# Kernel tuning notes

Hardware: AMD Instinct MI355X
Metric: run time of the kernel (lower is better)

The kernel has to match this reference:

```python
"""One inference step of a hybrid bidirectional RWKV-7 / Hyena diffusion backbone (DEPTH post-norm layers).

Each layer: adaLN modulation -> ONE combined input projection whose columns are split between
an RWKV-7 head group (16 heads x 64, bidirectional delta-rule scans) and a Hyena order-2 group
(1024 channels, centred FFT long convolutions) -> concat -> ONE output projection -> DeepNorm
post-LayerNorm; then a squared-ReLU MLP with adaLN modulation -> DeepNorm post-LayerNorm.
Context tokens are modulated by c_ctx and read only context tokens; latent tokens carry a grid
(row = t // GRID_W, col = t % GRID_W) and their RWKV scans start from the cached per-direction
final context states.

Inputs:
  x_prompt   (BATCH, SEQ, D_MODEL)        context tokens of new requests (group i)
  x_sample   (DEC_BATCH, DEC_SEQ, D_MODEL) noisy latent tokens (group ii)
  c          (DEC_BATCH, D_MODEL)          conditioning vectors of group ii
  state_rwkv (DEC_BATCH, DEPTH, 2, N_HEADS, HEAD_DIM, HEAD_DIM) cached final context RWKV states
             (axis 2: 0 = forward scan, 1 = backward scan) for PAST_LEN context tokens
  c_ctx      (D_MODEL,) learned context modulation vector, then per-layer weights.
Output tuple (y_prompt, y_sample, new_state_rwkv):
  y_prompt       (BATCH, SEQ, D_MODEL)
  y_sample       (DEC_BATCH, DEC_SEQ, D_MODEL)
  new_state_rwkv (BATCH, DEPTH, 2, N_HEADS, HEAD_DIM, HEAD_DIM)
"""
import math
import jax, jax.numpy as jnp
from jax import lax

D_MODEL = 2048
BATCH = 16
SEQ = 256
DEPTH = 2
DEC_BATCH = 4
DEC_SEQ = 1024

GRID_W = 64
D_MIX = D_MODEL
D_RWKV = D_MIX // 2
D_HYENA = D_MIX - D_RWKV
HEAD_DIM = 64
N_HEADS = D_RWKV // HEAD_DIM
LORA_W = 64
LORA_A = 64
LORA_G = 160
D_FF = 4 * D_MODEL
FILT_BANDS = 16
FILT_EMB = 1 + 2 * FILT_BANDS
FILT_HIDDEN = 64
HYENA_ORDER = 2
N_DIR = 2
N_CONV = 3 * D_RWKV + 3 * D_HYENA
D_IN = N_CONV + LORA_W + LORA_A + LORA_G
ALPHA = (2 * DEPTH) ** 0.25
BETA = (8 * DEPTH) ** -0.25
LN_EPS = 1e-5
GN_EPS = 64e-5
FILT_TARGET = 1e-2
FAST_DECAY_PCT = 0.3
SLOW_DECAY_PCT = 1.5
DECAY_SCALE = math.exp(-0.5)


def layer_norm(x, g=None, b=None, eps=LN_EPS):
    xf = x.astype(jnp.float32)
    mu = jnp.mean(xf, axis=-1, keepdims=True)
    var = jnp.mean(jnp.square(xf - mu), axis=-1, keepdims=True)
    y = (xf - mu) * lax.rsqrt(var + eps)
    if g is not None:
        y = y * g.astype(jnp.float32) + b.astype(jnp.float32)
    return y.astype(x.dtype)


def short_conv(u, w, on_grid):
    """Centred depthwise conv. u (B, L, C), w (3, 3, C).
    Latent tokens: 3x3 conv over the (ROWS, GRID_W) grid; context: width-3 1D conv with the centre row."""
    bsz, seq, ch = u.shape
    if on_grid:
        rows = seq // GRID_W
        y = lax.conv_general_dilated(
            u.reshape(bsz, rows, GRID_W, ch), w[:, :, None, :].astype(u.dtype),
            window_strides=(1, 1), padding='SAME',
            dimension_numbers=('NHWC', 'HWIO', 'NHWC'), feature_group_count=ch)
        return y.reshape(bsz, seq, ch)
    wr = w[1].astype(u.dtype)
    up = jnp.pad(u, ((0, 0), (1, 1), (0, 0)))
    return up[:, :-2] * wr[0] + up[:, 1:-1] * wr[1] + up[:, 2:] * wr[2]


def wkv_scan(s0, r, w, k, v, kk, iclr, reverse):
    """RWKV-7 delta-rule scan: S_t = S_{t-1}(diag(w_t) - kk_t^T (kk_t*a_t)) + v_t^T k_t, o_t = S_t r_t.
    s0 (B, H, N, N) [value, key]; others (B, L, H, N)."""
    b = kk * iclr

    def step(S, inp):
        r_t, w_t, k_t, v_t, kk_t, b_t = inp
        sa = jnp.einsum('bhvk,bhk->bhv', S, kk_t)
        S = S * w_t[:, :, None, :] - sa[..., None] * b_t[:, :, None, :] + v_t[..., None] * k_t[:, :, None, :]
        o_t = jnp.einsum('bhvk,bhk->bhv', S, r_t)
        return S, o_t

    xs = tuple(jnp.moveaxis(t, 1, 0) for t in (r, w, k, v, kk, b))
    S, o = lax.scan(step, s0, xs, reverse=reverse)
    return S, jnp.moveaxis(o, 0, 1)


def rwkv_mixer(r, k, v, xw, xa, xg, p, s0):
    """Bidirectional RWKV-7 time mixing. r,k,v (B, L, D_RWKV) f32; s0 (B, 2, H, N, N)."""
    bsz, seq, _ = r.shape

    def heads(t):
        return t.reshape(bsz, seq, N_HEADS, HEAD_DIM)

    kk = heads(k * p['k_k'].astype(jnp.float32))
    kk = kk * lax.rsqrt(jnp.sum(kk * kk, axis=-1, keepdims=True) + 1e-12)
    g = jax.nn.sigmoid(xg) @ p['g_up'].astype(jnp.float32)
    rh, vh = heads(r), heads(v)
    r_k = p['r_k'].astype(jnp.float32)
    outs, states, bonus = [], [], []
    for d in range(N_DIR):
        logw = -DECAY_SCALE * jax.nn.sigmoid(p['w0'][d].astype(jnp.float32) + jnp.tanh(xw) @ p['w_up'][d].astype(jnp.float32))
        iclr = jax.nn.sigmoid(p['a0'][d].astype(jnp.float32) + xa @ p['a_up'][d].astype(jnp.float32))
        kd = heads(k * (1.0 + (iclr - 1.0) * p['k_a'].astype(jnp.float32)))
        S, o = wkv_scan(s0[:, d].astype(jnp.float32), rh, heads(jnp.exp(logw)), kd, vh, kk, heads(iclr), reverse=(d == 1))
        outs.append(o)
        states.append(S)
        bonus.append(jnp.sum(rh * kd * r_k, axis=-1, keepdims=True) * vh)
    o = outs[0] + outs[1]
    mu = jnp.mean(o, axis=-1, keepdims=True)
    var = jnp.mean(jnp.square(o - mu), axis=-1, keepdims=True)
    o = ((o - mu) * lax.rsqrt(var + GN_EPS)).reshape(bsz, seq, D_RWKV)
    o = o * p['ln_g'].astype(jnp.float32) + p['ln_b'].astype(jnp.float32)
    o = (o + (bonus[0] + bonus[1]).reshape(bsz, seq, D_RWKV)) * g
    return o, jnp.stack(states, axis=1)


def hyena_filters(seq, p):
    """Implicit filters from positions 0..seq-1: (seq, HYENA_ORDER, N_DIR, D_HYENA)."""
    t = jnp.linspace(0.0, 1.0, seq, dtype=jnp.float32)[:, None]
    w = (2.0 * math.pi / seq) * jnp.arange(seq, dtype=jnp.float32)[:, None]
    f = jnp.linspace(1e-4, FILT_BANDS - 1, FILT_BANDS, dtype=jnp.float32)[None, :]
    z = jnp.concatenate([t, jnp.cos(f * w), -jnp.sin(f * w)], axis=-1)
    freq = p['filt_freq'].astype(jnp.float32)
    h = jnp.sin(freq[0] * (z @ p['filt_w1'].astype(jnp.float32) + p['filt_b1'].astype(jnp.float32)))
    h = jnp.sin(freq[1] * (h @ p['filt_w2'].astype(jnp.float32) + p['filt_b2'].astype(jnp.float32)))
    h = (h @ p['filt_w3'].astype(jnp.float32)).reshape(seq, HYENA_ORDER, N_DIR, D_HYENA)
    max_decay = math.log(FILT_TARGET) / FAST_DECAY_PCT
    min_decay = math.log(FILT_TARGET) / SLOW_DECAY_PCT
    deltas = jnp.abs(jnp.linspace(min_decay, max_decay, D_HYENA, dtype=jnp.float32))
    h = h * jnp.exp(-t * deltas)[:, None, None, :]
    return h / jnp.sum(jnp.abs(h), axis=(0, 2), keepdims=True)


def fft_long_conv(u, h_f, h_b, bias):
    """Centred long conv: y_t = sum_{s<=t} h_f[t-s] u_s + sum_{s>t} h_b[s-t] u_s + bias*u_t. u (B, L, C)."""
    seq, ch = h_f.shape
    k2 = jnp.concatenate([h_f, jnp.zeros((1, ch), jnp.float32), h_b[1:][::-1]], axis=0)
    y = jnp.fft.irfft(jnp.fft.rfft(u, n=2 * seq, axis=1) * jnp.fft.rfft(k2, axis=0)[None], n=2 * seq, axis=1)[:, :seq]
    return y + u * bias


def hyena_mixer(v, x1, x2, p):
    """Order-2 Hyena: z = x1 * (h1 * v), y = x2 * (h2 * z). Inputs (B, L, D_HYENA) f32."""
    h = hyena_filters(v.shape[1], p)
    bias = p['hyena_bias'].astype(jnp.float32)
    z = x1 * fft_long_conv(v, h[:, 0, 0], h[:, 0, 1], bias[0])
    return x2 * fft_long_conv(z, h[:, 1, 0], h[:, 1, 1], bias[1])


def trunk_layer(x, cond, p, s0, on_grid):
    """x (B, L, D); cond (B or 1, D); s0 (B, 2, H, N, N) initial RWKV states."""
    mod = (jax.nn.silu(cond) @ p['w_ada'] + p['b_ada'])[:, None, :]
    sh1, sc1, g1, sh2, sc2, g2 = jnp.split(mod, 6, axis=-1)
    h = layer_norm(x) * (1.0 + sc1) + sh1
    proj = h @ p['w_in']
    cv = short_conv(proj[..., :N_CONV], p['conv_w'], on_grid).astype(jnp.float32)
    r = cv[..., 0:D_RWKV]
    k = cv[..., D_RWKV:2 * D_RWKV]
    v = cv[..., 2 * D_RWKV:3 * D_RWKV]
    o3 = 3 * D_RWKV
    hv = cv[..., o3:o3 + D_HYENA]
    hx1 = cv[..., o3 + D_HYENA:o3 + 2 * D_HYENA]
    hx2 = cv[..., o3 + 2 * D_HYENA:o3 + 3 * D_HYENA]
    lo = proj[..., N_CONV:].astype(jnp.float32)
    xw = lo[..., :LORA_W]
    xa = lo[..., LORA_W:LORA_W + LORA_A]
    xg = lo[..., LORA_W + LORA_A:]
    a_out, S = rwkv_mixer(r, k, v, xw, xa, xg, p, s0)
    b_out = hyena_mixer(hv, hx1, hx2, p)
    mix = jnp.concatenate([a_out, b_out], axis=-1).astype(x.dtype) @ p['w_out']
    x = layer_norm(ALPHA * x + g1 * mix, p['ln1_g'], p['ln1_b'])
    h = layer_norm(x) * (1.0 + sc2) + sh2
    ff = jnp.square(jax.nn.relu(h @ p['mlp_w1'])) @ p['mlp_w2']
    x = layer_norm(ALPHA * x + g2 * ff, p['ln2_g'], p['ln2_b'])
    return x, S


def setup_inputs(seed: int = 0) -> dict:
    key = jax.random.key(seed)
    ks = jax.random.split(key, 40)

    def nrm(i, shape, scale):
        return scale * jax.random.normal(ks[i], shape, jnp.float32)

    col_scale = jnp.ones((D_IN,), jnp.float32)
    col_scale = col_scale.at[2 * D_RWKV:3 * D_RWKV].set(BETA).at[3 * D_RWKV:3 * D_RWKV + D_HYENA].set(BETA)
    w_in = nrm(7, (DEPTH, D_MODEL, D_IN), D_MODEL ** -0.5) * col_scale
    conv_w = nrm(8, (DEPTH, 3, 3, N_CONV), 0.2).at[:, 1, 1, :].add(1.0)
    return {
        'x_prompt': nrm(0, (BATCH, SEQ, D_MODEL), 1.0),
        'x_sample': nrm(1, (DEC_BATCH, DEC_SEQ, D_MODEL), 1.0),
        'c': nrm(2, (DEC_BATCH, D_MODEL), 1.0),
        'state_rwkv': nrm(3, (DEC_BATCH, DEPTH, N_DIR, N_HEADS, HEAD_DIM, HEAD_DIM), 0.3),
        'c_ctx': nrm(4, (D_MODEL,), 1.0),
        'w_ada': nrm(5, (DEPTH, D_MODEL, 6 * D_MODEL), 0.5 * D_MODEL ** -0.5),
        'b_ada': nrm(6, (DEPTH, 6 * D_MODEL), 0.02),
        'w_in': w_in,
        'conv_w': conv_w,
        'lora_w_up': nrm(9, (DEPTH, N_DIR, LORA_W, D_RWKV), 0.1),
        'lora_w0': nrm(10, (DEPTH, N_DIR, D_RWKV), 1.0),
        'lora_a_up': nrm(11, (DEPTH, N_DIR, LORA_A, D_RWKV), 0.5 * LORA_A ** -0.5),
        'lora_a0': nrm(12, (DEPTH, N_DIR, D_RWKV), 0.5),
        'lora_g_up': nrm(13, (DEPTH, LORA_G, D_RWKV), LORA_G ** -0.5),
        'rwkv_k_k': 0.85 + nrm(14, (DEPTH, D_RWKV), 0.1),
        'rwkv_k_a': 1.0 + nrm(15, (DEPTH, D_RWKV), 0.1),
        'rwkv_r_k': nrm(16, (DEPTH, N_HEADS, HEAD_DIM), 0.1),
        'rwkv_ln_g': 1.0 + nrm(17, (DEPTH, D_RWKV), 0.1),
        'rwkv_ln_b': nrm(18, (DEPTH, D_RWKV), 0.02),
        'filt_w1': nrm(19, (DEPTH, FILT_EMB, FILT_HIDDEN), FILT_EMB ** -0.5),
        'filt_b1': nrm(20, (DEPTH, FILT_HIDDEN), 0.1),
        'filt_w2': nrm(21, (DEPTH, FILT_HIDDEN, FILT_HIDDEN), FILT_HIDDEN ** -0.5),
        'filt_b2': nrm(22, (DEPTH, FILT_HIDDEN), 0.1),
        'filt_w3': nrm(23, (DEPTH, FILT_HIDDEN, HYENA_ORDER * N_DIR * D_HYENA), FILT_HIDDEN ** -0.5),
        'filt_freq': 1.0 + nrm(24, (DEPTH, 2, FILT_HIDDEN), 0.1),
        'hyena_bias': nrm(25, (DEPTH, HYENA_ORDER, D_HYENA), 0.5),
        'w_out': nrm(26, (DEPTH, D_MIX, D_MODEL), BETA * D_MIX ** -0.5),
        'ln1_g': 1.0 + nrm(27, (DEPTH, D_MODEL), 0.1),
        'ln1_b': nrm(28, (DEPTH, D_MODEL), 0.02),
        'ln2_g': 1.0 + nrm(29, (DEPTH, D_MODEL), 0.1),
        'ln2_b': nrm(30, (DEPTH, D_MODEL), 0.02),
        'mlp_w1': nrm(31, (DEPTH, D_MODEL, D_FF), D_MODEL ** -0.5),
        'mlp_w2': nrm(32, (DEPTH, D_FF, D_MODEL), BETA * D_FF ** -0.5),
    }


def reference(x_prompt, x_sample, c, state_rwkv, c_ctx, w_ada, b_ada, w_in, conv_w,
              lora_w_up, lora_w0, lora_a_up, lora_a0, lora_g_up, rwkv_k_k, rwkv_k_a, rwkv_r_k,
              rwkv_ln_g, rwkv_ln_b, filt_w1, filt_b1, filt_w2, filt_b2, filt_w3, filt_freq,
              hyena_bias, w_out, ln1_g, ln1_b, ln2_g, ln2_b, mlp_w1, mlp_w2):
    xp, xs = x_prompt, x_sample
    n_ctx_req = x_prompt.shape[0]
    ctx_states = []
    for i in range(DEPTH):
        p = {
            'w_ada': w_ada[i], 'b_ada': b_ada[i], 'w_in': w_in[i], 'conv_w': conv_w[i],
            'w_up': lora_w_up[i], 'w0': lora_w0[i], 'a_up': lora_a_up[i], 'a0': lora_a0[i],
            'g_up': lora_g_up[i], 'k_k': rwkv_k_k[i], 'k_a': rwkv_k_a[i], 'r_k': rwkv_r_k[i],
            'ln_g': rwkv_ln_g[i], 'ln_b': rwkv_ln_b[i],
            'filt_w1': filt_w1[i], 'filt_b1': filt_b1[i], 'filt_w2': filt_w2[i], 'filt_b2': filt_b2[i],
            'filt_w3': filt_w3[i], 'filt_freq': filt_freq[i], 'hyena_bias': hyena_bias[i],
            'w_out': w_out[i], 'ln1_g': ln1_g[i], 'ln1_b': ln1_b[i], 'ln2_g': ln2_g[i], 'ln2_b': ln2_b[i],
            'mlp_w1': mlp_w1[i], 'mlp_w2': mlp_w2[i],
        }
        s_zero = jnp.zeros((n_ctx_req, N_DIR, N_HEADS, HEAD_DIM, HEAD_DIM), jnp.float32)
        xp, s_ctx = trunk_layer(xp, c_ctx[None, :], p, s_zero, on_grid=False)
        ctx_states.append(s_ctx)
        xs, _ = trunk_layer(xs, c, p, state_rwkv[:, i], on_grid=True)
    new_state_rwkv = jnp.stack(ctx_states, axis=1).astype(x_prompt.dtype)
    return (xp, xs, new_state_rwkv)
```

## Files before the change

kernel.hip:

```cpp
#include <hip/hip_runtime.h>
#include <hip/hip_cooperative_groups.h>
#include <cstdio>
#include <cstdint>
namespace cg = cooperative_groups;

namespace pg8 {
#define PG8_LAS __attribute__((address_space(3)))
typedef unsigned short bf16_t;
typedef short bf16x8 __attribute__((ext_vector_type(8)));
typedef float f32x4 __attribute__((ext_vector_type(4)));
typedef unsigned u32x4 __attribute__((ext_vector_type(4)));
constexpr int BM = 256, BK = 64, HALF = 128, HTB = HALF * BK * 2  , STAGE_BYTES = 8 * HTB, NXCD = 8, WGM = 8;

__host__ __device__ __forceinline__ int lds_byte(int r, int c) { const int st = (r >> 4) * 2 + (c >> 5), rr = r & 15, cc = c & 31, ob = rr * 64 + cc * 2; return st * 1024 + (ob ^ (((ob >> 9) & 1) << 5)); }
__host__ __device__ __forceinline__ void stage_rc(int b, int& R, int& C) { const int st = b / 1024, sb = b % 1024, swz = sb ^ (((sb >> 9) & 1) << 5); R = (st >> 1) * 16 + swz / 64; C = (st & 1) * 32 + (swz % 64) / 2; }
__host__ __device__ __forceinline__ int perm32(int rho) { const int n = rho >> 4, i = rho & 15; return 8 * (i >> 2) + 4 * n + (i & 3); }

struct Unit { int pm, pn; };
struct Gemm { const bf16_t* A; const bf16_t* Bt; int M, N, K; };

struct StaticOrder {
    int nM, nN, nwg, G, c;
    __host__ __device__ void init(int M, int N, int G_, int c_) { nM = M / BM; nN = N / BM; nwg = nM * nN; G = G_; c = c_; }
    __host__ __device__ bool next(int i, Unit& u) const {
        const long L = (long)i * G + c; if (L >= nwg) return false;
        int wgid = (int)L; { const int q = nwg / NXCD, r = nwg % NXCD, xcd = wgid % NXCD, off = wgid / NXCD; wgid = (xcd < r ? xcd * (q + 1) : r * (q + 1) + (xcd - r) * q) + off; }
        const int nig = WGM * nN, gid = wgid / nig, fm = gid * WGM, gsz = (nM - fm) < WGM ? (nM - fm) : WGM;
        u.pm = fm + ((wgid % nig) % gsz); u.pn = (wgid % nig) / gsz; return true;
    }
    __device__ __forceinline__ void a_ready(const Unit&) const {}
    __device__ __forceinline__ void done(const Unit&) const {}
};

typedef __bf16 bf16x2v __attribute__((ext_vector_type(2)));
typedef float f32x2v __attribute__((ext_vector_type(2)));
__device__ __forceinline__ unsigned cvt_pk_bf16(float lo, float hi) { const f32x2v v = {lo, hi}; const bf16x2v b = __builtin_convertvector(v, bf16x2v); return __builtin_bit_cast(unsigned, b); }
typedef float f32x2 __attribute__((ext_vector_type(2)));

__device__ __forceinline__ float sigm(float x) { return 1.f / (1.f + __expf(-x)); }
struct EpiProj {
    static constexpr bool PERM = false, AFTER_DRAIN = false;
    float* proj; bf16_t* lact;
    __device__ __forceinline__ void operator()(const f32x4 (&acc)[2][2][4][2], const Unit& u, int wr, int wc, int fr, int fq) const {
        const int row0 = u.pm * BM + wr * 64 + fr, col0 = u.pn * BM + wc * 32 + 4 * fq;
        if (u.pn < 24) {
#pragma unroll
            for (int ai = 0; ai < 2; ++ai)
#pragma unroll
                for (int m = 0; m < 4; ++m) { float* rowp = proj + (size_t)(row0 + ai * HALF + m * 16) * 6144 + col0;
#pragma unroll
                    for (int bj = 0; bj < 2; ++bj)
#pragma unroll
                        for (int n = 0; n < 2; ++n) *(f32x4*)(rowp + bj * HALF + n * 16) = acc[ai][bj][m][n]; }
        } else {
#pragma unroll
            for (int ai = 0; ai < 2; ++ai)
#pragma unroll
                for (int m = 0; m < 4; ++m) { bf16_t* rowp = lact + (size_t)(row0 + ai * HALF + m * 16) * 384;
#pragma unroll
                    for (int bj = 0; bj < 2; ++bj)
#pragma unroll
                        for (int n = 0; n < 2; ++n) {
                            const int cl = col0 - 6144 + bj * HALF + n * 16;
                            if (cl < 384) {
                                f32x4 v = acc[ai][bj][m][n];
                                if (cl < 64) { v[0] = tanhf(v[0]); v[1] = tanhf(v[1]); v[2] = tanhf(v[2]); v[3] = tanhf(v[3]); }
                                else if (cl < 128) { }
                                else if (cl < 288) { v[0] = sigm(v[0]); v[1] = sigm(v[1]); v[2] = sigm(v[2]); v[3] = sigm(v[3]); }
                                else { v = (f32x4){0.f, 0.f, 0.f, 0.f}; }
                                uint2 w; w.x = cvt_pk_bf16(v[0], v[1]); w.y = cvt_pk_bf16(v[2], v[3]);
                                *(uint2*)(rowp + cl) = w;
                            }
                        } }
        }
    }
};
struct EpiLora {
    static constexpr bool PERM = false, AFTER_DRAIN = false;
    float* arr0; size_t arr_stride;
    const float* w0; const float* a0;
    __device__ __forceinline__ void operator()(const f32x4 (&acc)[2][2][4][2], const Unit& u, int wr, int wc, int fr, int fq) const {
        const int which = u.pn >> 2;
        const int row0 = u.pm * BM + wr * 64 + fr, col0 = (u.pn & 3) * BM + wc * 32 + 4 * fq;
        float* base = arr0 + (size_t)which * arr_stride;
        const float* bptr = which < 2 ? w0 + which * 1024 : a0 + ((which - 2) & 1) * 1024;
        const float bsc = which < 4 ? 1.f : 0.f;
#pragma unroll
        for (int ai = 0; ai < 2; ++ai)
#pragma unroll
            for (int m = 0; m < 4; ++m) { float* rowp = base + (size_t)(row0 + ai * HALF + m * 16) * 1024 + col0;
#pragma unroll
                for (int bj = 0; bj < 2; ++bj)
#pragma unroll
                    for (int n = 0; n < 2; ++n) {
                        const f32x4 bvv = *(const f32x4*)(bptr + col0 + bj * HALF + n * 16);
                        f32x4 v = acc[ai][bj][m][n] + bvv * bsc;
#pragma unroll
                        for (int e = 0; e < 4; ++e) { const float sg = sigm(v[e]); const float ex = __expf(-0.6065306597126334f * sg); v[e] = which < 2 ? ex : (which < 4 ? sg : v[e]); }
                        *(f32x4*)(rowp + bj * HALF + n * 16) = v;
                    } }
    }
};
struct EpiRes {
    static constexpr bool PERM = false, AFTER_DRAIN = false;
    float* X; const float* gate;
    float alpha;
    __device__ __forceinline__ void operator()(const f32x4 (&acc)[2][2][4][2], const Unit& u, int wr, int wc, int fr, int fq) const {
        const int row0 = u.pm * BM + wr * 64 + fr, col0 = u.pn * BM + wc * 32 + 4 * fq;
        const int bidx = u.pm < 16 ? 0 : 1 + ((u.pm - 16) >> 2);
        const float* gp = gate + (size_t)bidx * 12288 + col0;
        f32x4 gv[2][2];
#pragma unroll
        for (int bj = 0; bj < 2; ++bj)
#pragma unroll
            for (int n = 0; n < 2; ++n) gv[bj][n] = *(const f32x4*)(gp + bj * HALF + n * 16);
#pragma unroll
        for (int ai = 0; ai < 2; ++ai)
#pragma unroll
            for (int m = 0; m < 4; ++m) { float* rowp = X + (size_t)(row0 + ai * HALF + m * 16) * 2048 + col0;
#pragma unroll
                for (int bj = 0; bj < 2; ++bj)
#pragma unroll
                    for (int n = 0; n < 2; ++n) {
                        f32x4* p = (f32x4*)(rowp + bj * HALF + n * 16);
                        const f32x4 xv = *p;
                        *p = xv * alpha + gv[bj][n] * acc[ai][bj][m][n];
                    } }
    }
};
struct EpiRelu2 {
    static constexpr bool PERM = true, AFTER_DRAIN = false;
    bf16_t* O; int ldc;
    __device__ __forceinline__ void operator()(const f32x4 (&acc)[2][2][4][2], const Unit& u, int wr, int wc, int fr, int fq) const {
        const int row0 = u.pm * BM + wr * 64 + fr, col0 = u.pn * BM + wc * 32 + 8 * fq;
#pragma unroll
        for (int ai = 0; ai < 2; ++ai)
#pragma unroll
            for (int m = 0; m < 4; ++m) { bf16_t* rowp = O + (size_t)(row0 + ai * HALF + m * 16) * ldc + col0;
#pragma unroll
                for (int bj = 0; bj < 2; ++bj) { f32x4 v0 = acc[ai][bj][m][0], v1 = acc[ai][bj][m][1];
#pragma unroll
                    for (int e = 0; e < 4; ++e) { const float a = fmaxf(v0[e], 0.f), b = fmaxf(v1[e], 0.f); v0[e] = a * a; v1[e] = b * b; }
                    u32x4 w; w.x = cvt_pk_bf16(v0[0], v0[1]); w.y = cvt_pk_bf16(v0[2], v0[3]); w.z = cvt_pk_bf16(v1[0], v1[1]); w.w = cvt_pk_bf16(v1[2], v1[3]);
                    *(u32x4*)(rowp + bj * HALF) = w; } }
    }
};

template <class Epi, class Sched, bool ALIGN_EPI = false, bool SP2 = false>
__device__ __forceinline__ void gemm_phase(PG8_LAS unsigned char* lds, const Gemm g, const Sched& S, const Epi& E) {
    int tid = threadIdx.x; asm volatile("" : "+v"(tid)); const int wid = __builtin_amdgcn_readfirstlane(tid >> 6), lane = tid & 63, wr = wid >> 2, wc = wid & 3, fr = lane & 15, fq = lane >> 4;
    const int K = g.K, nt = K / BK;
    unsigned voffA[2], voffB[2];
#pragma unroll
    for (int i = 0; i < 2; ++i) { int R, C; stage_rc(tid * 16 + i * 8192, R, C); const int Rb = Epi::PERM ? ((R & ~31) + perm32(R & 31)) : R;
        voffA[i] = (unsigned)(R * K + C) * 2u; voffB[i] = (unsigned)(Rb * K + C) * 2u; }
    const size_t kstep = (size_t)(BK * 2);
    const size_t hstep = (size_t)HALF * K * 2;
    const size_t tstep = 2 * hstep;
    const unsigned ldsw = (unsigned)wid * 1024u;
    const int aoff = lds_byte(wr * 64 + fr, fq * 8), boff = lds_byte(wc * 32 + fr, fq * 8);
#define PG8_SA(b, h) (((b) * 2 + (h)) * HTB)
#define PG8_SB(b, h) ((4 + (b) * 2 + (h)) * HTB)
#define PG8_STAGE(bufoff, gbase, voff) do { _Pragma("unroll") for (int _i = 0; _i < 2; ++_i) \
        __builtin_amdgcn_global_load_lds((const unsigned*)((const char*)(gbase) + (voff)[_i]), (PG8_LAS unsigned*)(lds + (bufoff) + ldsw + _i * 8192), 16, 0, 0); } while (0)
#define PG8_LDA(dst, b, h) do { _Pragma("unroll") for (int m = 0; m < 4; ++m) _Pragma("unroll") for (int k = 0; k < 2; ++k) dst[m][k] = *(const PG8_LAS bf16x8*)(lds + PG8_SA(b, h) + aoff + m * 2048 + k * 1024); } while (0)
#define PG8_LDB(dst, b, h) do { _Pragma("unroll") for (int n = 0; n < 2; ++n) _Pragma("unroll") for (int k = 0; k < 2; ++k) dst[n][k] = *(const PG8_LAS bf16x8*)(lds + PG8_SB(b, h) + boff + n * 2048 + k * 1024); } while (0)
#define PG8_MMA(ai, bj, At, Bt) do { __builtin_amdgcn_s_setprio(1); _Pragma("unroll") for (int m = 0; m < 4; ++m) _Pragma("unroll") for (int n = 0; n < 2; ++n) _Pragma("unroll") for (int k = 0; k < 2; ++k) \
        acc[ai][bj][m][n] = __builtin_amdgcn_mfma_f32_16x16x32_bf16(Bt[n][k], At[m][k], acc[ai][bj][m][n], 0, 0, 0); __builtin_amdgcn_s_setprio(0); } while (0)
#define PG8_WAIT_V(n) asm volatile("s_waitcnt vmcnt(" #n ")" ::: "memory")
#define PG8_WAIT_L(n) asm volatile("s_waitcnt lgkmcnt(" #n ")" ::: "memory")
#define PG8_BAR __builtin_amdgcn_s_barrier()
#define PG8_SCHED __builtin_amdgcn_sched_barrier(0)
    Unit cur, nxt; int ui = 0;
    if (!S.next(0, cur)) return;
    f32x4 acc[2][2][4][2];
#pragma unroll
    for (int a = 0; a < 2; ++a)
#pragma unroll
        for (int b = 0; b < 2; ++b)
#pragma unroll
            for (int m = 0; m < 4; ++m)
#pragma unroll
                for (int n = 0; n < 2; ++n) acc[a][b][m][n] = (f32x4){0.f, 0.f, 0.f, 0.f};
    bf16x8 At[4][2], B0[2][2], B1[2][2];
    const char* cA = (const char*)g.A + (size_t)cur.pm * tstep; const char* cB = (const char*)g.Bt + (size_t)cur.pn * tstep;
    S.a_ready(cur);
    if constexpr (SP2) {
        PG8_STAGE(PG8_SB(0, 0), cB, voffB); PG8_STAGE(PG8_SB(0, 1), cB + hstep, voffB); PG8_STAGE(PG8_SA(0, 0), cA, voffA); PG8_STAGE(PG8_SA(0, 1), cA + hstep, voffA);
        if (wr == 1) PG8_BAR;
        PG8_WAIT_V(2); PG8_BAR;
        PG8_STAGE(PG8_SB(1, 0), cB + kstep, voffB); PG8_STAGE(PG8_SA(1, 0), cA + kstep, voffA); PG8_STAGE(PG8_SB(1, 1), cB + hstep + kstep, voffB);
        PG8_WAIT_V(6); PG8_BAR;
    } else {
        PG8_STAGE(PG8_SB(0, 0), cB, voffB); PG8_STAGE(PG8_SA(0, 0), cA, voffA); PG8_STAGE(PG8_SB(0, 1), cB + hstep, voffB); PG8_STAGE(PG8_SA(0, 1), cA + hstep, voffA);
        if (wr == 1) PG8_BAR;
        PG8_WAIT_V(4); PG8_BAR;
        PG8_STAGE(PG8_SB(1, 0), cB + kstep, voffB); PG8_STAGE(PG8_SA(1, 0), cA + kstep, voffA); PG8_STAGE(PG8_SB(1, 1), cB + hstep + kstep, voffB);
        PG8_WAIT_V(6); PG8_BAR;
    }
    for (;;) {
        const bool has_next = S.next(ui + 1, nxt);
        const char* nA = has_next ? (const char*)g.A + (size_t)nxt.pm * tstep : cA; const char* nB = has_next ? (const char*)g.Bt + (size_t)nxt.pn * tstep : cB;
        for (int t = 0; t < nt; t += 2) {
            const bool last = (t == nt - 2);
            const char* a1 = cA + (size_t)(t + 1) * kstep;
            const char* a2 = last ? nA : cA + (size_t)(t + 2) * kstep; const char* b2 = last ? nB : cB + (size_t)(t + 2) * kstep;
            const char* a3 = a2 + kstep; const char* b3 = b2 + kstep;
            if (last && has_next) S.a_ready(nxt);
            if constexpr (SP2) {
            PG8_LDB(B0, 0, 0); PG8_LDB(B1, 0, 1); PG8_SCHED; PG8_LDA(At, 0, 0); PG8_STAGE(PG8_SA(1, 1), a1 + hstep, voffA);
            PG8_WAIT_V(8); PG8_WAIT_L(0); PG8_BAR; PG8_MMA(0, 0, At, B0); PG8_MMA(0, 1, At, B1); PG8_BAR; PG8_SCHED;
            PG8_LDA(At, 0, 1); PG8_STAGE(PG8_SB(0, 0), b2, voffB); PG8_STAGE(PG8_SB(0, 1), b2 + hstep, voffB); PG8_STAGE(PG8_SA(0, 0), a2, voffA);
            PG8_WAIT_V(8); PG8_WAIT_L(0); PG8_BAR; PG8_MMA(1, 0, At, B0); PG8_MMA(1, 1, At, B1); PG8_BAR; PG8_SCHED;
            PG8_LDB(B0, 1, 0); PG8_LDB(B1, 1, 1); PG8_SCHED; PG8_LDA(At, 1, 0); PG8_STAGE(PG8_SA(0, 1), a2 + hstep, voffA);
            PG8_WAIT_V(8); PG8_WAIT_L(0); PG8_BAR; PG8_MMA(0, 0, At, B0); PG8_MMA(0, 1, At, B1); PG8_BAR; PG8_SCHED;
            PG8_LDA(At, 1, 1); PG8_STAGE(PG8_SB(1, 0), b3, voffB); PG8_STAGE(PG8_SB(1, 1), b3 + hstep, voffB); PG8_STAGE(PG8_SA(1, 0), a3, voffA);
            PG8_WAIT_V(8); PG8_WAIT_L(0); PG8_BAR; PG8_MMA(1, 0, At, B0); PG8_MMA(1, 1, At, B1); PG8_BAR; PG8_SCHED;
            } else {
            PG8_LDB(B0, 0, 0); PG8_SCHED; PG8_LDA(At, 0, 0); PG8_STAGE(PG8_SA(1, 1), a1 + hstep, voffA);
            PG8_WAIT_L(8); PG8_BAR; PG8_WAIT_L(0); PG8_MMA(0, 0, At, B0); PG8_BAR; PG8_SCHED;
            PG8_LDB(B1, 0, 1); PG8_STAGE(PG8_SB(0, 0), b2, voffB);
            PG8_BAR; PG8_WAIT_L(0); PG8_MMA(0, 1, At, B1); PG8_BAR;
            PG8_LDA(At, 0, 1); PG8_STAGE(PG8_SA(0, 0), a2, voffA);
            PG8_BAR; PG8_WAIT_L(0); PG8_MMA(1, 0, At, B0); PG8_BAR; PG8_SCHED;
            PG8_STAGE(PG8_SB(0, 1), b2 + hstep, voffB);
            PG8_WAIT_V(6); PG8_BAR; PG8_MMA(1, 1, At, B1); PG8_BAR;
            PG8_LDB(B0, 1, 0); PG8_SCHED; PG8_LDA(At, 1, 0); PG8_STAGE(PG8_SA(0, 1), a2 + hstep, voffA);
            PG8_WAIT_L(8); PG8_BAR; PG8_WAIT_L(0); PG8_MMA(0, 0, At, B0); PG8_BAR; PG8_SCHED;
            PG8_LDB(B1, 1, 1); PG8_STAGE(PG8_SB(1, 0), b3, voffB);
            PG8_BAR; PG8_WAIT_L(0); PG8_MMA(0, 1, At, B1); PG8_BAR;
            PG8_LDA(At, 1, 1); PG8_STAGE(PG8_SA(1, 0), a3, voffA);
            PG8_BAR; PG8_WAIT_L(0); PG8_MMA(1, 0, At, B0); PG8_BAR; PG8_SCHED;
            PG8_STAGE(PG8_SB(1, 1), b3 + hstep, voffB);
            PG8_WAIT_V(6); PG8_BAR; PG8_MMA(1, 1, At, B1); PG8_BAR;
            }
        }
        if constexpr (ALIGN_EPI) { if (wr == 0) PG8_BAR; }
        if constexpr (!Epi::AFTER_DRAIN) { int fr2 = fr, fq2 = fq; asm volatile("" : "+v"(fr2), "+v"(fq2)); E(acc, cur, wr, wc, fr2, fq2); S.done(cur); }
        if (!has_next) break;
#pragma unroll
        for (int a = 0; a < 2; ++a)
#pragma unroll
            for (int b = 0; b < 2; ++b)
#pragma unroll
                for (int m = 0; m < 4; ++m)
#pragma unroll
                    for (int n = 0; n < 2; ++n) acc[a][b][m][n] = (f32x4){0.f, 0.f, 0.f, 0.f};
        cur = nxt; cA = nA; cB = nB; ++ui;
        if constexpr (ALIGN_EPI) { if (wr == 1) PG8_BAR; }
    }
    PG8_WAIT_V(0);
    if constexpr (!ALIGN_EPI) { if (wr == 0) PG8_BAR; }
    PG8_BAR;
    if constexpr (Epi::AFTER_DRAIN) { E.fused(acc, cur, wr, wc, fr, fq, lds, wid, lane); S.done(cur); }
#undef PG8_SA
#undef PG8_SB
#undef PG8_STAGE
#undef PG8_LDA
#undef PG8_LDB
#undef PG8_MMA
#undef PG8_WAIT_V
#undef PG8_WAIT_L
#undef PG8_BAR
#undef PG8_SCHED
}
}

using f4 = pg8::f32x4;
typedef unsigned short bf16_t;
constexpr int NT = 512;
constexpr int M = 8192, D = 2048, DR = 1024, NPAD = 6656, DFF = 8192, KL = 384, NL = 5120;
constexpr int DEPTH = 2;
constexpr float ALPHA = 1.4142135623730951f;
constexpr float LN_EPS = 1e-5f, GN_EPS = 64e-5f;
constexpr int LDS_BYTES = 147456;

constexpr size_t al256(size_t x) { return (x + 255) & ~(size_t)255; }
constexpr size_t FILT_CTX_PER = (size_t)2 * 1024 * 528, FILT_LAT_PER = (size_t)2 * 1024 * 2064;
constexpr size_t WS_MOD = 16384;
constexpr size_t WS_FH2 = al256(WS_MOD + (size_t)2 * 5 * 12288 * 4);
constexpr size_t WS_FILT = al256(WS_FH2 + (size_t)2 * 1280 * 64 * 4);
constexpr size_t WS_WIN = al256(WS_FILT + 2 * (FILT_CTX_PER + FILT_LAT_PER) * 4);
constexpr size_t WS_WOUT = WS_WIN + (size_t)NPAD * D * 2;
constexpr size_t WS_W1 = WS_WOUT + (size_t)D * D * 2;
constexpr size_t WS_W2 = WS_W1 + (size_t)DFF * D * 2;
constexpr size_t WS_WL = WS_W2 + (size_t)D * DFF * 2;
constexpr size_t WS_H = WS_WL + (size_t)NL * KL * 2;
constexpr size_t WS_MIX = WS_H + (size_t)M * D * 2;
constexpr size_t WS_LACT = WS_MIX + (size_t)M * D * 2;
constexpr size_t WS_PROJ = WS_LACT + (size_t)M * KL * 2;
constexpr size_t WS_RW = WS_PROJ + (size_t)M * 6144 * 4;
constexpr size_t WS_HT = WS_RW + (size_t)9 * M * 1024 * 4;
constexpr size_t WS_FILTB = WS_HT + (size_t)3 * 1024 * M * 2;
constexpr size_t FILTB_CTX = (size_t)2 * 1024 * 520, FILTB_LAT = (size_t)2 * 1024 * 2056, FILTB_PER = FILTB_CTX + FILTB_LAT;
constexpr size_t WS_END = WS_FILTB + 2 * FILTB_PER * 2;
static_assert(WS_END <= (size_t)805306368, "workspace map too large");
constexpr size_t AS = (size_t)M * 1024;
constexpr size_t OUT_STATE = (size_t)16777216;

__device__ __forceinline__ int tid_l() { int t = threadIdx.x; asm volatile("" : "+v"(t)); return t; }
struct Params { const float* in[33]; float* out; unsigned char* ws; int ph_lo, ph_hi; };
typedef const __attribute__((address_space(4))) Params CParams;

__device__ __forceinline__ float wave_sum(float v) {
#pragma unroll
    for (int o = 1; o < 64; o <<= 1) v += __shfl_xor(v, o);
    return v;
}
typedef __bf16 bf16x2_t __attribute__((ext_vector_type(2)));
typedef float f32x2_t __attribute__((ext_vector_type(2)));
__device__ __forceinline__ unsigned pk2(float lo, float hi) { const f32x2_t v = {lo, hi}; const bf16x2_t b = __builtin_convertvector(v, bf16x2_t); return __builtin_bit_cast(unsigned, b); }
__device__ __forceinline__ bf16_t f2bf(float f) { unsigned u = __float_as_uint(f); u += 0x7FFFu + ((u >> 16) & 1u); return (bf16_t)(u >> 16); }
__device__ __forceinline__ float bf2f(unsigned short b) { return __uint_as_float(((unsigned)b) << 16); }
__device__ __forceinline__ float sigmf(float x) { return 1.f / (1.f + __expf(-x)); }

__device__ __forceinline__ void ph_mod(CParams& P, float* lds) {
    const int tid = tid_l();
    float* scond = lds;
    float* red = lds + 5 * 2048;
    const float* c = P.in[2]; const float* cctx = P.in[4];
    for (int i = tid; i < 5 * 2048; i += NT) { const int b = i >> 11, k = i & 2047; const float x = b == 0 ? cctx[k] : c[(b - 1) * 2048 + k]; scond[i] = x / (1.f + __expf(-x)); }
    __syncthreads();
    const float* w_ada = P.in[5]; const float* b_ada = P.in[6];
    float* mod = (float*)(P.ws + WS_MOD);
    const int kg = tid >> 5, c4 = tid & 31;
    for (int item = blockIdx.x; item < 192; item += gridDim.x) {
        const int l = item / 96, c0 = (item % 96) * 128;
        f4 acc[5];
#pragma unroll
        for (int b = 0; b < 5; ++b) acc[b] = (f4){0.f, 0.f, 0.f, 0.f};
        const float* wp = w_ada + ((size_t)l * 2048 + kg * 128) * 12288 + c0 + c4 * 4;
        const float* sc = scond + kg * 128;
#pragma unroll 8
        for (int k = 0; k < 128; ++k) {
            const f4 w = *(const f4*)(wp + (size_t)k * 12288);
#pragma unroll
            for (int b = 0; b < 5; ++b) acc[b] += w * sc[b * 2048 + k];
        }
#pragma unroll
        for (int b = 0; b < 5; ++b) *(f4*)(red + (kg * 5 + b) * 128 + c4 * 4) = acc[b];
        __syncthreads();
        for (int idx = tid; idx < 640; idx += NT) {
            const int b = idx >> 7, cc = idx & 127; float s = 0.f;
#pragma unroll
            for (int g = 0; g < 16; ++g) s += red[(g * 5 + b) * 128 + cc];
            mod[(size_t)(l * 5 + b) * 12288 + c0 + cc] = s + b_ada[(size_t)l * 12288 + c0 + cc];
        }
        __syncthreads();
    }
}

__device__ __forceinline__ void ph_filt_hidden(CParams& P) {
    const int lane = tid_l() & 63, wave = tid_l() >> 6;
    const int gw = blockIdx.x * 8 + wave, ngw = gridDim.x * 8;
    float* fh2 = (float*)(P.ws + WS_FH2);
    for (int it = gw; it < 2 * 1280; it += ngw) {
        const int l = it / 1280, q = it % 1280;
        const int seq = q < 256 ? 256 : 1024, p = q < 256 ? q : q - 256;
        const float t = (float)p / (float)(seq - 1);
        const float wang = (float)(6.283185307179586 / (double)seq) * (float)p;
        float z = 0.f;
        if (lane == 0) z = t;
        else if (lane <= 32) {
            const int fi = (lane - 1) & 15; const float st = (float)fi / 15.f; const float f = 1e-4f * (1.f - st) + 15.f * st;
            z = lane <= 16 ? cosf(f * wang) : -sinf(f * wang);
        }
        const float* w1 = P.in[19] + (size_t)l * 33 * 64; const float* b1 = P.in[20] + l * 64;
        const float* w2 = P.in[21] + (size_t)l * 64 * 64; const float* b2 = P.in[22] + l * 64;
        const float* fr = P.in[24] + l * 128;
        float a = b1[lane];
        for (int i = 0; i < 33; ++i) a += __shfl(z, i) * w1[i * 64 + lane];
        const float h1 = sinf(fr[lane] * a);
        float a2 = b2[lane];
        for (int i = 0; i < 64; ++i) a2 += __shfl(h1, i) * w2[i * 64 + lane];
        const float h2 = sinf(fr[64 + lane] * a2);
        fh2[((size_t)l * 1280 + q) * 64 + lane] = h2;
    }
}

__device__ __forceinline__ void transpose_item(const float* W, int K, int N, bf16_t* WT, float* scr, int item, int lane) {
    const int nblk = N / 32, kb = item / nblk, nb = item % nblk, k0 = 64 * kb, n0 = 32 * nb;
#pragma unroll 8
    for (int i = 0; i < 32; ++i) { const int kk = 2 * i + (lane >> 5); scr[kk * 33 + (lane & 31)] = W[(size_t)(k0 + kk) * N + n0 + (lane & 31)]; }
    asm volatile("s_waitcnt lgkmcnt(0)" ::: "memory");
    const int c = lane & 7;
#pragma unroll
    for (int j = 0; j < 4; ++j) { const int n = (lane >> 3) + 8 * j; const float* s = scr + (8 * c) * 33 + n;
        uint4 o; o.x = pk2(s[0 * 33], s[1 * 33]); o.y = pk2(s[2 * 33], s[3 * 33]); o.z = pk2(s[4 * 33], s[5 * 33]); o.w = pk2(s[6 * 33], s[7 * 33]);
        *(uint4*)(WT + (size_t)(n0 + n) * K + k0 + 8 * c) = o; }
    asm volatile("s_waitcnt lgkmcnt(0)" ::: "memory");
}
__device__ __forceinline__ void ph_convert(CParams& P, int l, float* lds) {
    const int lane = tid_l() & 63, wave = tid_l() >> 6;
    const int gw = blockIdx.x * 8 + wave, ngw = gridDim.x * 8;
    float* scr = lds + wave * (64 * 33);
    constexpr int I_IN = 32 * 201, I_OUT = 32 * 64, I_1 = 32 * 256, I_2 = 128 * 64;
    const float* w_in = P.in[7] + (size_t)l * 2048 * 6432; const float* w_out = P.in[26] + (size_t)l * 2048 * 2048;
    const float* w1 = P.in[31] + (size_t)l * 2048 * 8192; const float* w2 = P.in[32] + (size_t)l * 8192 * 2048;
    bf16_t* WIN = (bf16_t*)(P.ws + WS_WIN); bf16_t* WOUT = (bf16_t*)(P.ws + WS_WOUT); bf16_t* W1 = (bf16_t*)(P.ws + WS_W1); bf16_t* W2 = (bf16_t*)(P.ws + WS_W2);
    for (int it = gw; it < I_IN + I_OUT + I_1 + I_2; it += ngw) {
        int r = it;
        if (r < I_IN) { transpose_item(w_in, 2048, 6432, WIN, scr, r, lane); continue; } r -= I_IN;
        if (r < I_OUT) { transpose_item(w_out, 2048, 2048, WOUT, scr, r, lane); continue; } r -= I_OUT;
        if (r < I_1) { transpose_item(w1, 2048, 8192, W1, scr, r, lane); continue; } r -= I_1;
        transpose_item(w2, 8192, 2048, W2, scr, r, lane);
    }
    { uint4* z = (uint4*)(WIN + (size_t)6432 * 2048); const int n16 = 224 * 2048 * 2 / 16;
      for (int i = blockIdx.x * NT + tid_l(); i < n16; i += gridDim.x * NT) z[i] = make_uint4(0, 0, 0, 0); }
    { bf16_t* WL = (bf16_t*)(P.ws + WS_WL);
      const float* wup = P.in[9] + (size_t)l * 2 * 64 * 1024; const float* aup = P.in[11] + (size_t)l * 2 * 64 * 1024; const float* gup = P.in[13] + (size_t)l * 160 * 1024;
      for (int i = blockIdx.x * NT + tid_l(); i < NL * KL; i += gridDim.x * NT) {
          const int n = i / KL, k = i % KL; const int which = n >> 10, c = n & 1023; float v = 0.f;
          if (which < 2) { if (k < 64) v = wup[((size_t)which * 64 + k) * 1024 + c]; }
          else if (which < 4) { if (k >= 64 && k < 128) v = aup[((size_t)(which - 2) * 64 + (k - 64)) * 1024 + c]; }
          else { if (k >= 128 && k < 288) v = gup[(size_t)(k - 128) * 1024 + c]; }
          WL[i] = f2bf(v);
      } }
}

__device__ __forceinline__ void row_pass(const float* src, float* dstX, const float* ag, const float* ab, const float* msh, const float* msc, bf16_t* hrow, int lane) {
    f4 v[8]; float s = 0.f;
#pragma unroll
    for (int j = 0; j < 8; ++j) { v[j] = *(const f4*)(src + j * 256 + lane * 4); s += (v[j][0] + v[j][1]) + (v[j][2] + v[j][3]); }
    if (ag) {
        const float mean = wave_sum(s) * (1.f / 2048.f); float s2 = 0.f;
#pragma unroll
        for (int j = 0; j < 8; ++j) { v[j] = v[j] - mean; s2 += (v[j][0] * v[j][0] + v[j][1] * v[j][1]) + (v[j][2] * v[j][2] + v[j][3] * v[j][3]); }
        const float rstd = rsqrtf(wave_sum(s2) * (1.f / 2048.f) + LN_EPS);
        s = 0.f;
#pragma unroll
        for (int j = 0; j < 8; ++j) { const f4 g = *(const f4*)(ag + j * 256 + lane * 4), b = *(const f4*)(ab + j * 256 + lane * 4);
            v[j] = v[j] * rstd * g + b; s += (v[j][0] + v[j][1]) + (v[j][2] + v[j][3]); }
    }
#pragma unroll
    for (int j = 0; j < 8; ++j) *(f4*)(dstX + j * 256 + lane * 4) = v[j];
    if (msh) {
        const float mean = wave_sum(s) * (1.f / 2048.f); float s2 = 0.f;
#pragma unroll
        for (int j = 0; j < 8; ++j) { v[j] = v[j] - mean; s2 += (v[j][0] * v[j][0] + v[j][1] * v[j][1]) + (v[j][2] * v[j][2] + v[j][3] * v[j][3]); }
        const float rstd = rsqrtf(wave_sum(s2) * (1.f / 2048.f) + LN_EPS);
#pragma unroll
        for (int j = 0; j < 8; ++j) { const f4 sh = *(const f4*)(msh + j * 256 + lane * 4), sc = *(const f4*)(msc + j * 256 + lane * 4);
            const f4 h = v[j] * rstd * (sc + 1.f) + sh;
            uint2 w; w.x = pk2(h[0], h[1]); w.y = pk2(h[2], h[3]);
            *(uint2*)(hrow + j * 256 + lane * 4) = w; }
    }
}
__device__ __forceinline__ void ph_rowpass(CParams& P, int mode, int l) {
    const int lane = tid_l() & 63, wave = tid_l() >> 6;
    const int gw = blockIdx.x * 8 + wave, ngw = gridDim.x * 8;
    const float* mod = (const float*)(P.ws + WS_MOD);
    bf16_t* H = (bf16_t*)(P.ws + WS_H);
    for (int m = gw; m < M; m += ngw) {
        const int bidx = m < 4096 ? 0 : 1 + ((m - 4096) >> 10);
        const float* src; const float* ag = nullptr; const float* ab = nullptr; const float* msh = nullptr; const float* msc = nullptr;
        float* dst = P.out + (size_t)m * 2048;
        if (mode == 0) { src = m < 4096 ? P.in[0] + (size_t)m * 2048 : P.in[1] + (size_t)(m - 4096) * 2048;
            msh = mod + (size_t)(0 * 5 + bidx) * 12288; msc = msh + 2048; }
        else if (mode == 1) { src = dst; ag = P.in[27] + l * 2048; ab = P.in[28] + l * 2048;
            msh = mod + (size_t)(l * 5 + bidx) * 12288 + 3 * 2048; msc = msh + 2048; }
        else { src = dst; ag = P.in[29] + l * 2048; ab = P.in[30] + l * 2048;
            if (l + 1 < DEPTH) { msh = mod + (size_t)((l + 1) * 5 + bidx) * 12288; msc = msh + 2048; } }
        row_pass(src, dst, ag, ab, msh, msc, H + (size_t)m * 2048, lane);
    }
}

__device__ __forceinline__ void ph_filt_final(CParams& P, float* lds) {
    const int tid = tid_l(); const int cl = tid & 31, ps = tid >> 5;
    float* red = lds;
    for (int item = blockIdx.x; item < 256; item += gridDim.x) {
        const int cgp = item & 31, o = (item >> 5) & 1, ss = (item >> 6) & 1, l = item >> 7;
        const int L = ss ? 1024 : 256, GL = 2 * L + 16;
        const int c = cgp * 32 + cl;
        const float* h2 = (const float*)(P.ws + WS_FH2) + ((size_t)l * 1280 + (ss ? 256 : 0)) * 64;
        const float* w3 = P.in[23] + (size_t)l * 64 * 4096;
        float wf[64], wb[64];
#pragma unroll
        for (int j = 0; j < 64; ++j) { wf[j] = w3[(size_t)j * 4096 + (o * 2 + 0) * 1024 + c]; wb[j] = w3[(size_t)j * 4096 + (o * 2 + 1) * 1024 + c]; }
        const float st = (float)c / 1023.f;
        const float delta = fabsf(-3.0701134573253943f * (1.f - st) + -15.350567286626972f * st);
        float* gg = (float*)(P.ws + WS_FILT) + (size_t)l * (FILT_CTX_PER + FILT_LAT_PER) + (ss ? FILT_CTX_PER : 0) + ((size_t)o * 1024 + c) * GL;
        float asum = 0.f;
        for (int p = ps; p < L; p += 16) {
            const float* hp = h2 + (size_t)p * 64;
            float af = 0.f, ab = 0.f;
#pragma unroll
            for (int j4 = 0; j4 < 16; ++j4) { const f4 hv = *(const f4*)(hp + j4 * 4);
#pragma unroll
                for (int e = 0; e < 4; ++e) { af += hv[e] * wf[j4 * 4 + e]; ab += hv[e] * wb[j4 * 4 + e]; } }
            const float t = (float)p / (float)(L - 1);
            const float dec = expf(-t * delta);
            af *= dec; ab *= dec;
            asum += fabsf(af) + fabsf(ab);
            gg[p + L + 7] = af;
            if (p > 0) gg[L + 7 - p] = ab;
        }
        if (ps == 0) { for (int x = 0; x < 8; ++x) gg[x] = 0.f; for (int x = 2 * L + 7; x < GL; ++x) gg[x] = 0.f; }
        red[ps * 32 + cl] = asum;
        __syncthreads();
        float tot = 0.f;
#pragma unroll
        for (int g = 0; g < 16; ++g) tot += red[g * 32 + cl];
        const float inv = 1.f / tot;
        __syncthreads();
        bf16_t* gr = (bf16_t*)(P.ws + WS_FILTB) + (size_t)l * FILTB_PER + (ss ? FILTB_CTX : 0) + ((size_t)o * 1024 + c) * (2 * L + 8);
        for (int p = ps; p < L; p += 16) {
            gr[L - 1 - p] = f2bf(gg[p + L + 7] * inv);
            if (p > 0) gr[L - 1 + p] = f2bf(gg[L + 7 - p] * inv);
        }
        if (ps == 0) { for (int x = 2 * L - 1; x < 2 * L + 8; ++x) gr[x] = 0; }
    }
}

template <bool LAT>
__device__ __forceinline__ void convprep_item(CParams& P, int l, float* tile, int ct, int m0, int lane, int wave) {
    constexpr int NR = LAT ? 3 : 1;
    const float* proj = (const float*)(P.ws + WS_PROJ);
    float* RW = (float*)(P.ws + WS_RW);
    const float* cw = P.in[8] + (size_t)l * 9 * 6144;
    const int c = ct * 64 + lane;
    float wgt[9];
#pragma unroll
    for (int q = 0; q < 9; ++q) wgt[q] = cw[q * 6144 + c];
    const int row = LAT ? (((m0 - 4096) & 1023) >> 6) : 0;
    const int p0 = LAT ? wave * 8 : (m0 & 255) + wave * 8;
    constexpr int PMAX = LAT ? 63 : 255;
    const float* pc = proj + (size_t)(m0 + wave * 8) * 6144 + c;
    float u[NR][10];
#pragma unroll
    for (int ry = 0; ry < NR; ++ry) {
        const int dy = LAT ? ry - 1 : 0;
        const bool rok = LAT ? (row + dy >= 0 && row + dy <= 15) : true;
#pragma unroll
        for (int xx = 0; xx < 10; ++xx) {
            const int pp = p0 + xx - 1;
            const bool ok = rok && pp >= 0 && pp <= PMAX;
            u[ry][xx] = ok ? pc[(ptrdiff_t)(dy * 64 + xx - 1) * 6144] : 0.f;
        }
    }
    float y[8];
#pragma unroll
    for (int i = 0; i < 8; ++i) {
        float a = 0.f;
#pragma unroll
        for (int ry = 0; ry < NR; ++ry)
#pragma unroll
            for (int dx = 0; dx < 3; ++dx) a += u[ry][i + dx] * wgt[(LAT ? ry : 1) * 3 + dx];
        y[i] = a;
    }
    if (ct < 48) {
        const int arr = ct >> 4; const int cc = (ct & 15) * 64 + lane;
        float* dst = RW + (size_t)arr * AS + (size_t)(m0 + wave * 8) * 1024 + cc;
#pragma unroll
        for (int i = 0; i < 8; ++i) dst[(size_t)i * 1024] = y[i];
        if (arr == 1) {
            const float kkw = P.in[14][l * 1024 + cc];
            float* dk = RW + (size_t)3 * AS + (size_t)(m0 + wave * 8) * 1024 + cc;
#pragma unroll
            for (int i = 0; i < 8; ++i) { const float kr = y[i] * kkw; const float ssq = wave_sum(kr * kr); dk[(size_t)i * 1024] = kr * rsqrtf(ssq + 1e-12f); }
        }
    } else {
#pragma unroll
        for (int i = 0; i < 8; ++i) tile[lane * 65 + wave * 8 + i] = y[i];
    }
}
__device__ __forceinline__ void ph_convprep(CParams& P, int l, float* lds) {
    const int tid = tid_l(), lane = tid & 63, wave = tid >> 6;
    float* tile = lds;
    bf16_t* HT = (bf16_t*)(P.ws + WS_HT);
    for (int item = blockIdx.x; item < 128 * 96; item += gridDim.x) {
        const int ct = item % 96, tt = item / 96;
        const int m0 = tt * 64;
        if (m0 >= 4096) convprep_item<true>(P, l, tile, ct, m0, lane, wave);
        else convprep_item<false>(P, l, tile, ct, m0, lane, wave);
        if (ct >= 48) {
            __syncthreads();
            const int which = (ct - 48) >> 4; const int cbase = ((ct - 48) & 15) * 64;
#pragma unroll
            for (int i = 0; i < 8; ++i) { const int ch = wave * 8 + i; HT[((size_t)which * 1024 + cbase + ch) * M + m0 + lane] = f2bf(tile[ch * 65 + lane]); }
            __syncthreads();
        }
    }
}

typedef float f32x16 __attribute__((ext_vector_type(16)));
typedef short s16x8 __attribute__((ext_vector_type(8)));
typedef short s16x4 __attribute__((ext_vector_type(4)));
typedef unsigned u32x4_t __attribute__((ext_vector_type(4)));
#define MFMA16(a, b, c) __builtin_amdgcn_mfma_f32_16x16x32_bf16((a), (b), (c), 0, 0, 0)
__device__ __forceinline__ s16x8 mk8(unsigned a, unsigned b, unsigned c, unsigned d) { u32x4_t v = {a, b, c, d}; return __builtin_bit_cast(s16x8, v); }
__device__ __forceinline__ s16x8 pack_lo(f4 x) { return mk8(pk2(x[0], x[1]), pk2(x[2], x[3]), 0u, 0u); }
__device__ __forceinline__ s16x8 pack_2(f4 lo, f4 hi) { return mk8(pk2(lo[0], lo[1]), pk2(lo[2], lo[3]), pk2(hi[0], hi[1]), pk2(hi[2], hi[3])); }
constexpr int SC_KQ = 0, SC_RQ = 2304, SC_KD = 4608, SC_BD = 6912, SC_KDCT = 9216, SC_NBDCT = 11264, SC_VT = 13312, SC_GC = 15360, SC_BUF = 15616;

__device__ __forceinline__ void chain_chunk(const unsigned char* buf, f4 (&H)[4][4], float* gO, int mrow0, int mstep, int lane) {
    const int r = lane & 15, g = lane >> 4;
    const f4 z = (f4){0.f, 0.f, 0.f, 0.f};
    const unsigned char* rb = buf + r * 144 + g * 16;
    const s16x8 fKq0 = *(const s16x8*)(rb + SC_KQ), fKq1 = *(const s16x8*)(rb + SC_KQ + 64);
    const s16x8 fRq0 = *(const s16x8*)(rb + SC_RQ), fRq1 = *(const s16x8*)(rb + SC_RQ + 64);
    const s16x8 fKd0 = *(const s16x8*)(rb + SC_KD), fKd1 = *(const s16x8*)(rb + SC_KD + 64);
    const s16x8 fBd0 = *(const s16x8*)(rb + SC_BD), fBd1 = *(const s16x8*)(rb + SC_BD + 64);
    f4 Xd = MFMA16(fKq1, fBd1, MFMA16(fKq0, fBd0, z));
    f4 XTd = MFMA16(fBd1, fKq1, MFMA16(fBd0, fKq0, z));
    f4 MkkT = MFMA16(fKd1, fKq1, MFMA16(fKd0, fKq0, z));
    f4 MrkT = MFMA16(fKd1, fRq1, MFMA16(fKd0, fRq0, z));
    f4 MrbT = MFMA16(fBd1, fRq1, MFMA16(fBd0, fRq0, z));
    f4 eye;
#pragma unroll
    for (int q = 0; q < 4; ++q) { const int ri = 4 * g + q;
        Xd[q] = ri > r ? -Xd[q] : 0.f; XTd[q] = ri < r ? -XTd[q] : 0.f; MkkT[q] = ri < r ? MkkT[q] : 0.f;
        MrkT[q] = ri <= r ? MrkT[q] : 0.f; MrbT[q] = ri <= r ? -MrbT[q] : 0.f; eye[q] = ri == r ? 1.f : 0.f; }
    const s16x8 pX = pack_lo(Xd), pXT = pack_lo(XTd);
    const f4 X2d = MFMA16(pXT, pX, z), X2Td = MFMA16(pX, pXT, z);
    const s16x8 pX2 = pack_lo(X2d), pX2T = pack_lo(X2Td);
    const f4 X4d = MFMA16(pX2T, pX2, z), X4Td = MFMA16(pX2, pX2T, z);
    const f4 X8d = MFMA16(pack_lo(X4Td), pack_lo(X4d), z);
    const f4 U1T = MFMA16(pack_lo(X2d + eye), pack_lo(XTd + eye), z);
    const f4 U2T = MFMA16(pack_lo(X4d + eye), pack_lo(U1T), z);
    const f4 TT = MFMA16(pack_lo(X8d + eye), pack_lo(U2T), z);
    const s16x8 fTT = pack_lo(TT), fMkkT = pack_lo(MkkT), fOrb = pack_2(MrkT, MrbT);
    const unsigned char* pb = buf + r * 144 + g * 8;
    const uint2 k0l = *(const uint2*)(pb + SC_KQ), k0h = *(const uint2*)(pb + SC_KQ + 32), k1l = *(const uint2*)(pb + SC_KQ + 64), k1h = *(const uint2*)(pb + SC_KQ + 96);
    const uint2 r0l = *(const uint2*)(pb + SC_RQ), r0h = *(const uint2*)(pb + SC_RQ + 32), r1l = *(const uint2*)(pb + SC_RQ + 64), r1h = *(const uint2*)(pb + SC_RQ + 96);
    const s16x8 aK0 = mk8(k0l.x, k0l.y, k0h.x, k0h.y), aK1 = mk8(k1l.x, k1l.y, k1h.x, k1h.y);
    const s16x8 aR0 = mk8(r0l.x, r0l.y, r0h.x, r0h.y), aR1 = mk8(r1l.x, r1l.y, r1h.x, r1h.y);
#pragma unroll
    for (int vt = 0; vt < 4; ++vt) {
        const s16x8 h0 = pack_2(H[0][vt], H[1][vt]), h1 = pack_2(H[2][vt], H[3][vt]);
        f4 P0 = MFMA16(aK1, h1, MFMA16(aK0, h0, z));
        f4 O = MFMA16(aR1, h1, MFMA16(aR0, h0, z));
        const uint2 vv = *(const uint2*)(buf + SC_VT + (16 * vt + r) * 32 + g * 8);
        P0 = MFMA16(fMkkT, mk8(vv.x, vv.y, 0u, 0u), P0);
        const f4 Pm = MFMA16(fTT, pack_lo(P0), z);
        const s16x8 fB = mk8(vv.x, vv.y, pk2(Pm[0], Pm[1]), pk2(Pm[2], Pm[3]));
        O = MFMA16(fOrb, fB, O);
#pragma unroll
        for (int q = 0; q < 4; ++q) gO[(ptrdiff_t)(mrow0 + mstep * (4 * g + q)) * 1024 + 16 * vt + r] = O[q];
#pragma unroll
        for (int kt = 0; kt < 4; ++kt) {
            const unsigned char* pk = buf + SC_KDCT + (16 * kt + r) * 32 + g * 8;
            const uint2 al = *(const uint2*)pk, ah = *(const uint2*)(pk + 2048);
            const f4 gc = *(const f4*)(buf + SC_GC + (16 * kt + 4 * g) * 4);
            H[kt][vt] = MFMA16(mk8(al.x, al.y, ah.x, ah.y), fB, H[kt][vt] * gc);
        }
    }
}
typedef float f32x8 __attribute__((ext_vector_type(8)));
struct RawH { f32x16 w; f32x8 r, k, v, kk, a; };
__device__ __forceinline__ void prep_load(RawH& R, const float* RW, int d, int hf, int mrow0, int mstep, int colx) {
#pragma unroll
    for (int t = 0; t < 16; ++t) R.w[t] = RW[(4 + d) * AS + (size_t)(mrow0 + mstep * t) * 1024 + colx];
#pragma unroll
    for (int j = 0; j < 8; ++j) { const size_t off = (size_t)(mrow0 + mstep * (8 * hf + j)) * 1024 + colx;
        R.r[j] = RW[off]; R.k[j] = RW[AS + off]; R.v[j] = RW[2 * AS + off]; R.kk[j] = RW[3 * AS + off]; R.a[j] = RW[(6 + d) * AS + off]; }
}
__device__ __forceinline__ void prep_proc(const RawH& R, unsigned char* buf, int hf, float ka, int lane) {
    float G = 1.f;
    if (hf) {
#pragma unroll
        for (int t = 0; t < 8; ++t) G *= R.w[t]; }
    float GC = 1.f;
#pragma unroll
    for (int t = 0; t < 16; ++t) GC *= R.w[t];
    f32x8 kdi, bdi;
#pragma unroll
    for (int j = 0; j < 8; ++j) {
        const int t = 8 * hf + j;
        *(bf16_t*)(buf + SC_KQ + t * 144 + lane * 2) = f2bf(R.kk[j] * G);
        G *= hf ? R.w[8 + j] : R.w[j];
        *(bf16_t*)(buf + SC_RQ + t * 144 + lane * 2) = f2bf(R.r[j] * G);
        const float iG = __builtin_amdgcn_rcpf(G);
        const float kd = R.k[j] * (1.f + (R.a[j] - 1.f) * ka), bb = R.kk[j] * R.a[j];
        kdi[j] = kd * iG; bdi[j] = bb * iG;
        *(bf16_t*)(buf + SC_KD + t * 144 + lane * 2) = f2bf(kdi[j]);
        *(bf16_t*)(buf + SC_BD + t * 144 + lane * 2) = f2bf(bdi[j]);
    }
    uint4 o1, o2, o3;
    o1.x = pk2(kdi[0] * GC, kdi[1] * GC); o1.y = pk2(kdi[2] * GC, kdi[3] * GC); o1.z = pk2(kdi[4] * GC, kdi[5] * GC); o1.w = pk2(kdi[6] * GC, kdi[7] * GC);
    o2.x = pk2(-bdi[0] * GC, -bdi[1] * GC); o2.y = pk2(-bdi[2] * GC, -bdi[3] * GC); o2.z = pk2(-bdi[4] * GC, -bdi[5] * GC); o2.w = pk2(-bdi[6] * GC, -bdi[7] * GC);
    o3.x = pk2(R.v[0], R.v[1]); o3.y = pk2(R.v[2], R.v[3]); o3.z = pk2(R.v[4], R.v[5]); o3.w = pk2(R.v[6], R.v[7]);
    *(uint4*)(buf + SC_KDCT + lane * 32 + hf * 16) = o1;
    *(uint4*)(buf + SC_NBDCT + lane * 32 + hf * 16) = o2;
    *(uint4*)(buf + SC_VT + lane * 32 + hf * 16) = o3;
    if (hf) *(float*)(buf + SC_GC + lane * 4) = GC;
}
__device__ __forceinline__ void scan_item(CParams& P, int l, float* ldsf, int type, int b, int h) {
    unsigned char* lds = (unsigned char*)ldsf;
    const int tid = tid_l(), lane = tid & 63, wave = __builtin_amdgcn_readfirstlane(tid >> 6);
    const int L = type ? 256 : 1024, NCH = L / 16; const int mbase = type ? b * 256 : 4096 + b * 1024;
    if (wave < 2) {
        const int d = wave; const int mstep = d ? -1 : 1; const int mfirst = mbase + (d ? L - 1 : 0);
        const unsigned char* cbuf = lds + d * 2 * SC_BUF;
        float* gO = (float*)(P.ws + WS_PROJ) + (size_t)d * AS + h * 64;
        const int r = lane & 15, g = lane >> 4;
        f4 H[4][4];
        if (type == 0) { const float* s0 = P.in[3] + ((((size_t)b * 2 + l) * 2 + d) * 16 + h) * 4096;
#pragma unroll
            for (int kt = 0; kt < 4; ++kt)
#pragma unroll
                for (int vt = 0; vt < 4; ++vt) H[kt][vt] = *(const f4*)(s0 + (16 * vt + r) * 64 + 16 * kt + 4 * g); }
        else {
#pragma unroll
            for (int kt = 0; kt < 4; ++kt)
#pragma unroll
                for (int vt = 0; vt < 4; ++vt) H[kt][vt] = (f4){0.f, 0.f, 0.f, 0.f}; }
        __syncthreads();
        for (int c = 0; c < NCH; ++c) {
            chain_chunk(cbuf + (c & 1) * SC_BUF, H, gO, mfirst + mstep * 16 * c, mstep, lane);
            __syncthreads();
        }
        if (type == 1) { float* so = P.out + OUT_STATE + ((((size_t)b * 2 + l) * 2 + d) * 16 + h) * 4096;
#pragma unroll
            for (int kt = 0; kt < 4; ++kt)
#pragma unroll
                for (int vt = 0; vt < 4; ++vt) *(f4*)(so + (16 * vt + r) * 64 + 16 * kt + 4 * g) = H[kt][vt]; }
    } else if (wave < 6) {
        const int d = (wave - 2) >> 1, hf = (wave - 2) & 1; const int mstep = d ? -1 : 1; const int mfirst = mbase + (d ? L - 1 : 0);
        unsigned char* cbuf = lds + d * 2 * SC_BUF;
        const float* RW = (const float*)(P.ws + WS_RW);
        const int colx = h * 64 + lane;
        const float ka = P.in[15][l * 1024 + colx];
        RawH RA, RB;
        prep_load(RA, RW, d, hf, mfirst, mstep, colx);
        for (int c = 0; c < NCH; c += 2) {
            prep_load(RB, RW, d, hf, mfirst + mstep * 16 * (c + 1), mstep, colx);
            prep_proc(RA, cbuf, hf, ka, lane);
            __syncthreads();
            if (c + 2 < NCH) prep_load(RA, RW, d, hf, mfirst + mstep * 16 * (c + 2), mstep, colx);
            prep_proc(RB, cbuf + SC_BUF, hf, ka, lane);
            __syncthreads();
        }
        __syncthreads();
    } else {
        for (int c = 0; c <= NCH; ++c) __syncthreads();
    }
}

template <int L>
__device__ __forceinline__ void hym_conv(const bf16_t* cps, const bf16_t* ubs, f32x16& acc) {
    constexpr int ND = (L == 1024) ? 39 : 15;
#pragma unroll 3
    for (int dd = 0; dd < ND; ++dd) {
#pragma unroll
        for (int kh = 0; kh < 2; ++kh) {
            const bf16_t* ap = cps - 32 * dd + 16 * kh; const bf16_t* bp = ubs - 32 * dd + 16 * kh;
            const s16x4 alo = *(const s16x4*)ap, ahi = *(const s16x4*)(ap + 4);
            const s16x8 av = __builtin_shufflevector(alo, ahi, 0, 1, 2, 3, 4, 5, 6, 7);
            const s16x8 bv = *(const s16x8*)bp;
            acc = __builtin_amdgcn_mfma_f32_32x32x16_bf16(av, bv, acc, 0, 0, 0);
        }
    }
}
template <int L>
__device__ __forceinline__ void hyena_item(CParams& P, int l, float* ldsf, int cp2) {
    constexpr bool LAT = (L == 1024); constexpr int NB = LAT ? 4 : 16; constexpr int GRL = 2 * L + 8; constexpr int ROWL = L + 448;
    bf16_t* sCP = (bf16_t*)ldsf;
    bf16_t* sU = sCP + 16 * GRL;
    bf16_t* sZ = sU + 2 * NB * ROWL;
    const int tid = tid_l(), lane = tid & 63, wave = tid >> 6;
    const int c0 = cp2 * 2; const int mbase = LAT ? 4096 : 0;
    bf16_t* HT = (bf16_t*)(P.ws + WS_HT);
    const bf16_t* filtb = (const bf16_t*)(P.ws + WS_FILTB) + (size_t)l * FILTB_PER + (LAT ? FILTB_CTX : 0);
    for (int idx = tid; idx < 2 * NB * 56; idx += NT) { const int row = idx / 56, q = idx % 56;
        const int off = row * ROWL + (q < 28 ? q * 8 : 224 + L + (q - 28) * 8);
        *(uint4*)(sU + off) = make_uint4(0, 0, 0, 0); *(uint4*)(sZ + off) = make_uint4(0, 0, 0, 0); }
    for (int idx = tid; idx < 2 * 512; idx += NT) { const int ch = idx >> 9, q = idx & 511;
        const uint4 v = *(const uint4*)(HT + (size_t)(c0 + ch) * M + mbase + 8 * q);
        const int b = (8 * q) / L, t = (8 * q) % L; *(uint4*)(sU + (ch * NB + b) * ROWL + 224 + t) = v; }
    for (int idx = tid; idx < 16 * GRL; idx += NT) { const int y = idx % GRL, k = idx / GRL; const int sft = k & 3, o = (k >> 2) & 1, ch = k >> 3;
        const bf16_t* src = filtb + ((size_t)o * 1024 + c0 + ch) * GRL;
        sCP[idx] = (y + sft < GRL) ? src[y + sft] : (bf16_t)0; }
    __syncthreads();
    const int ch = wave >> 2, nt = wave & 3; const int c = c0 + ch;
    const int r = lane & 31, h = lane >> 5; const int Il = r >> 2, bl = r & 3;
    const int I = LAT ? 8 * nt + Il : Il; const int b = LAT ? bl : 4 * nt + bl;
    const int dlo = LAT ? 8 * nt - 31 : -7;
    const int X0 = L - 1 - (32 * dlo + r - 8 * h); const int sft = X0 & 3;
    const int urow = (ch * NB + b) * ROWL + 224;
    const int uoff = urow + 32 * (I - dlo) + 8 * h;
    f32x16 acc;
#pragma unroll
    for (int i = 0; i < 16; ++i) acc[i] = 0.f;
    hym_conv<L>(sCP + ((ch * 2 + 0) * 4 + sft) * GRL + (X0 - sft), sU + uoff, acc);
    const float bias1 = P.in[25][(l * 2 + 0) * 1024 + c], bias2 = P.in[25][(l * 2 + 1) * 1024 + c];
    const size_t gcol = (size_t)c * M + mbase + b * L + 32 * I + 4 * h;
    float z[16];
#pragma unroll
    for (int g4 = 0; g4 < 4; ++g4) {
        const int t0 = 32 * I + 8 * g4 + 4 * h;
        const uint2 xv = *(const uint2*)(HT + (size_t)1 * 1024 * M + gcol + 8 * g4);
        const uint2 uv = *(const uint2*)(sU + urow + t0);
        const float x1[4] = {__uint_as_float(xv.x << 16), __uint_as_float(xv.x & 0xffff0000u), __uint_as_float(xv.y << 16), __uint_as_float(xv.y & 0xffff0000u)};
        const float uu[4] = {__uint_as_float(uv.x << 16), __uint_as_float(uv.x & 0xffff0000u), __uint_as_float(uv.y << 16), __uint_as_float(uv.y & 0xffff0000u)};
#pragma unroll
        for (int e = 0; e < 4; ++e) z[4 * g4 + e] = x1[e] * (acc[4 * g4 + e] + bias1 * uu[e]);
        uint2 w; w.x = pk2(z[4 * g4], z[4 * g4 + 1]); w.y = pk2(z[4 * g4 + 2], z[4 * g4 + 3]);
        *(uint2*)(sZ + urow + t0) = w;
    }
    __syncthreads();
#pragma unroll
    for (int i = 0; i < 16; ++i) acc[i] = 0.f;
    hym_conv<L>(sCP + ((ch * 2 + 1) * 4 + sft) * GRL + (X0 - sft), sZ + uoff, acc);
#pragma unroll
    for (int g4 = 0; g4 < 4; ++g4) {
        const uint2 xv = *(const uint2*)(HT + (size_t)2 * 1024 * M + gcol + 8 * g4);
        const float x2[4] = {__uint_as_float(xv.x << 16), __uint_as_float(xv.x & 0xffff0000u), __uint_as_float(xv.y << 16), __uint_as_float(xv.y & 0xffff0000u)};
        float o4[4];
#pragma unroll
        for (int e = 0; e < 4; ++e) o4[e] = x2[e] * (acc[4 * g4 + e] + bias2 * z[4 * g4 + e]);
        uint2 w; w.x = pk2(o4[0], o4[1]); w.y = pk2(o4[2], o4[3]);
        *(uint2*)(HT + gcol + 8 * g4) = w;
    }
    __syncthreads();
}

__device__ __forceinline__ void ph_scan_hyena(CParams& P, int l, float* lds) {
    const int G = gridDim.x; constexpr int total = 64 + 256 + 512 + 512;
    for (int r = 0; r * G < total; ++r) {
        const int pos = (r & 1) ? G - 1 - (int)blockIdx.x : (int)blockIdx.x; const int j = r * G + pos;
        if (j >= total) continue;
        if (j < 64) scan_item(P, l, lds, 0, j >> 4, j & 15);
        else if (j < 320) scan_item(P, l, lds, 1, (j - 64) >> 4, (j - 64) & 15);
        else if (j < 832) hyena_item<1024>(P, l, lds, j - 320);
        else hyena_item<256>(P, l, lds, j - 832);
    }
}

__device__ __forceinline__ void ph_combine(CParams& P, int l, float* lds) {
    const int lane = tid_l() & 63, wave = tid_l() >> 6;
    const int gw = blockIdx.x * 8 + wave, ngw = gridDim.x * 8;
    const float* RW = (const float*)(P.ws + WS_RW);
    const float* O = (const float*)(P.ws + WS_PROJ);
    bf16_t* mix = (bf16_t*)(P.ws + WS_MIX);
    for (int m = gw; m < M; m += ngw) {
        const size_t rowo = (size_t)m * 1024 + lane * 4;
#pragma unroll
        for (int qi = 0; qi < 4; ++qi) {
            const size_t idx = rowo + qi * 256; const int cc = qi * 256 + lane * 4;
            const f4 o0 = *(const f4*)(O + idx), o1 = *(const f4*)(O + AS + idx);
            const f4 r = *(const f4*)(RW + idx), k = *(const f4*)(RW + AS + idx), v = *(const f4*)(RW + 2 * AS + idx);
            const f4 a0 = *(const f4*)(RW + 6 * AS + idx), a1 = *(const f4*)(RW + 7 * AS + idx), g = *(const f4*)(RW + 8 * AS + idx);
            const f4 lg = *(const f4*)(P.in[17] + l * 1024 + cc), lb = *(const f4*)(P.in[18] + l * 1024 + cc);
            const f4 ka = *(const f4*)(P.in[15] + l * 1024 + cc), rk = *(const f4*)(P.in[16] + l * 1024 + cc);
            const f4 o = o0 + o1;
            const f4 kds = k * ((a0 + a1 - 2.f) * ka + 2.f);
            const f4 pb = r * kds * rk;
            float s1 = (o[0] + o[1]) + (o[2] + o[3]);
            float s2 = (o[0] * o[0] + o[1] * o[1]) + (o[2] * o[2] + o[3] * o[3]);
            float s3 = (pb[0] + pb[1]) + (pb[2] + pb[3]);
#pragma unroll
            for (int sh = 1; sh < 16; sh <<= 1) { s1 += __shfl_xor(s1, sh); s2 += __shfl_xor(s2, sh); s3 += __shfl_xor(s3, sh); }
            const float mu = s1 * (1.f / 64.f); const float var = fmaxf(s2 * (1.f / 64.f) - mu * mu, 0.f);
            const float rs = rsqrtf(var + GN_EPS);
            const f4 res = ((o - mu) * rs * lg + lb + v * s3) * g;
            uint2 w; w.x = pk2(res[0], res[1]); w.y = pk2(res[2], res[3]);
            *(uint2*)(mix + (size_t)m * 2048 + cc) = w;
        }
    }
    bf16_t* tile = (bf16_t*)lds;
    const bf16_t* HT = (const bf16_t*)(P.ws + WS_HT);
    for (int item = blockIdx.x; item < 16 * 128; item += gridDim.x) {
        const int c0 = (item & 15) * 64, m0 = (item >> 4) * 64;
#pragma unroll
        for (int i = 0; i < 8; ++i) { const int ci = wave * 8 + i; tile[ci * 66 + lane] = HT[(size_t)(c0 + ci) * M + m0 + lane]; }
        __syncthreads();
#pragma unroll
        for (int i = 0; i < 8; ++i) { const int mi = wave * 8 + i; mix[(size_t)(m0 + mi) * 2048 + 1024 + c0 + lane] = tile[lane * 66 + mi]; }
        __syncthreads();
    }
}

#define XB_TMO      128
#define XB_XCNT(j)  (256  + 64 * (j))
#define XB_XSUB(j)  (1280 + 64 * (j))
#define XB_XGEN(j)  (2304 + 64 * (j))
#define XB_TOP      3328
#define XB_TOPGEN   3392
#define XCD_BAR_WORDS 3456
#define XB_SPIN_CAP (1u << 18)
#define LAS __attribute__((address_space(3)))

__device__ __forceinline__ unsigned xb_ld(unsigned* p)              { return __hip_atomic_load(p, __ATOMIC_RELAXED, __HIP_MEMORY_SCOPE_AGENT); }
__device__ __forceinline__ unsigned xb_add(unsigned* p, unsigned v) { return __hip_atomic_fetch_add(p, v, __ATOMIC_RELAXED, __HIP_MEMORY_SCOPE_AGENT); }
__device__ __forceinline__ unsigned xb_xcc_id() { return (unsigned)__builtin_amdgcn_s_getreg((3 << 11) | 20) & 0xFu; }
#define XB_SPIN(cond, bar) do { unsigned _sp = 0; while (cond) { __builtin_amdgcn_s_sleep(1); \
    if ((++_sp & 255u) == 0u) { if (xb_ld(&(bar)[XB_TMO])) break; if (_sp > XB_SPIN_CAP) { atomicAdd(&(bar)[XB_TMO], 1u); break; } } } } while (0)

struct XcdBarrier {
    unsigned* bar; unsigned x;
    volatile LAS unsigned* st;
};

__device__ __forceinline__ XcdBarrier xcd_barrier_post(unsigned* bar, volatile LAS unsigned* st) {
    XcdBarrier b; b.bar = bar; b.x = xb_xcc_id(); b.st = st;
    if (threadIdx.x == 0) (void)xb_add(&bar[XB_XCNT(b.x)], 1u);
    return b;
}
__device__ __forceinline__ void xcd_barrier_complete(unsigned* bar, unsigned x, unsigned& nloc, unsigned& nx) {
    const unsigned G = gridDim.x * gridDim.y * gridDim.z;
    unsigned sum, cnt, mine, sp = 0u;
    for (;;) {
        sum = 0u; cnt = 0u; mine = 0u;
#pragma unroll
        for (unsigned j = 0; j < 16; ++j) { const unsigned c = xb_ld(&bar[XB_XCNT(j)]); sum += c; cnt += (c > 0u) ? 1u : 0u; mine = (j == x) ? c : mine; }
        if (sum == G) break;
        __builtin_amdgcn_s_sleep(1);
        if ((++sp & 255u) == 0u) { if (xb_ld(&bar[XB_TMO])) break; if (sp > XB_SPIN_CAP) { atomicAdd(&bar[XB_TMO], 1u); break; } }
    }
    nloc = mine > 0u ? mine : 1u; nx = cnt > 0u ? cnt : 1u;
}

__device__ __forceinline__ void xcd_barrier(const XcdBarrier& b) {
    asm volatile("s_waitcnt vmcnt(0)" ::: "memory");
    __syncthreads();
    if (threadIdx.x == 0) {
        unsigned* bar = b.bar;
        __builtin_amdgcn_s_waitcnt(0);
        unsigned nloc = b.st[0], nx = b.st[1];
        if (nloc == 0u) { xcd_barrier_complete(bar, b.x, nloc, nx); b.st[0] = nloc; b.st[1] = nx; }
        const unsigned old = xb_add(&bar[XB_XSUB(b.x)], 1u);
        const unsigned gen = old / nloc;
        if (old + 1u == (gen + 1u) * nloc) {
            __builtin_amdgcn_fence(__ATOMIC_RELEASE, "agent");
            asm volatile("s_waitcnt vmcnt(0)" ::: "memory");
            const unsigned og = xb_add(&bar[XB_TOP], 1u);
            const unsigned tg = og / nx;
            if (og + 1u == (tg + 1u) * nx) xb_add(&bar[XB_TOPGEN], 1u);
            else XB_SPIN(xb_ld(&bar[XB_TOPGEN]) == tg, bar);
            __builtin_amdgcn_fence(__ATOMIC_ACQUIRE, "agent");
            xb_add(&bar[XB_XGEN(b.x)], 1u);
            asm volatile("s_waitcnt vmcnt(0)" ::: "memory");
        } else {
            XB_SPIN(xb_ld(&bar[XB_XGEN(b.x)]) == gen, bar);
            __builtin_amdgcn_fence(__ATOMIC_ACQUIRE, "agent");
            asm volatile("s_waitcnt vmcnt(0)" ::: "memory");
        }
    }
    __syncthreads();
}


constexpr int NPH = 2 + 9 * DEPTH;
#ifndef PHM
#define PHM 1023
#endif
#ifndef DUPM
#define DUPM 0
#endif
#ifndef XSYNC
#define XSYNC 0
#endif
__global__ void __launch_bounds__(NT, 2) mega(Params Pv) {
    extern __shared__ __attribute__((aligned(16))) unsigned char lds_raw[];
    cg::grid_group grid = cg::this_grid();
    float* ldsf = (float*)lds_raw;
    PG8_LAS unsigned char* ldsg = (PG8_LAS unsigned char*)lds_raw;
    const int G = gridDim.x, bid = blockIdx.x;
    const int ph_lo = Pv.ph_lo, ph_hi = Pv.ph_hi;
    volatile LAS unsigned* xst = (volatile LAS unsigned*)(lds_raw + (LDS_BYTES - 16));
    if (threadIdx.x == 0) { xst[0] = 0u; xst[1] = 0u; }
    __syncthreads();
    XcdBarrier xbar = xcd_barrier_post((unsigned*)Pv.ws, xst);
    for (int ph = ph_lo; ph < ph_hi; ++ph) {
        const int nrep = (ph >= 2 && ((DUPM >> ((ph - 2) % 9)) & 1)) ? 2 : ((ph < 2 && ((DUPM >> (10 + ph)) & 1)) ? 2 : 1);
        for (int rep = 0; rep < nrep; ++rep) {
        CParams* kp = (CParams*)__builtin_amdgcn_kernarg_segment_ptr(); asm volatile("" : "+s"(kp));
        CParams& P = *kp;
        if (ph == 0 && (PHM & 1)) { ph_mod(P, ldsf); ph_filt_hidden(P); __syncthreads(); ph_convert(P, 0, ldsf); }
        else if (ph == 1 && (PHM & 2)) { ph_rowpass(P, 0, 0); ph_filt_final(P, ldsf); }
        else {
            const int l = (ph - 2) / 9, s = (ph - 2) % 9;
            const float* mod = (const float*)(P.ws + WS_MOD);
            if (s == 0 && (PHM & 4)) {
                pg8::Gemm g{(const bf16_t*)(P.ws + WS_H), (const bf16_t*)(P.ws + WS_WIN), M, NPAD, D}; pg8::StaticOrder S; S.init(M, NPAD, G, bid);
                pg8::EpiProj E{(float*)(P.ws + WS_PROJ), (bf16_t*)(P.ws + WS_LACT)};
                pg8::gemm_phase<pg8::EpiProj, pg8::StaticOrder, true, true>(ldsg, g, S, E);
            } else if (s == 1 && (PHM & 8)) {
                pg8::Gemm g{(const bf16_t*)(P.ws + WS_LACT), (const bf16_t*)(P.ws + WS_WL), M, NL, KL}; pg8::StaticOrder S; S.init(M, NL, G, bid);
                pg8::EpiLora E{(float*)(P.ws + WS_RW) + 4 * AS, AS, P.in[10] + l * 2048, P.in[12] + l * 2048};
                pg8::gemm_phase<pg8::EpiLora, pg8::StaticOrder, true, true>(ldsg, g, S, E);
                __syncthreads();
                ph_convprep(P, l, ldsf);
            } else if (s == 2 && (PHM & 16)) { ph_scan_hyena(P, l, ldsf); }
            else if (s == 3 && (PHM & 32)) { ph_combine(P, l, ldsf); }
            else if ((s == 4 || s == 7) && (PHM & 64)) {
                pg8::Gemm g{(const bf16_t*)(P.ws + (s == 4 ? WS_MIX : WS_PROJ)), (const bf16_t*)(P.ws + (s == 4 ? WS_WOUT : WS_W2)), M, D, s == 4 ? D : DFF}; pg8::StaticOrder S; S.init(M, D, G, bid);
                pg8::EpiRes E{P.out, mod + (size_t)l * 5 * 12288 + (s == 4 ? 2 : 5) * 2048, ALPHA};
                pg8::gemm_phase<pg8::EpiRes, pg8::StaticOrder, true, true>(ldsg, g, S, E);
            } else if (s == 5 && (PHM & 128)) { ph_rowpass(P, 1, l); }
            else if (s == 6 && (PHM & 256)) {
                pg8::Gemm g{(const bf16_t*)(P.ws + WS_H), (const bf16_t*)(P.ws + WS_W1), M, DFF, D}; pg8::StaticOrder S; S.init(M, DFF, G, bid);
                pg8::EpiRelu2 E{(bf16_t*)(P.ws + WS_PROJ), DFF};
                pg8::gemm_phase<pg8::EpiRelu2, pg8::StaticOrder, true, true>(ldsg, g, S, E);
            } else if (PHM & 512) { ph_rowpass(P, 2, l); if (l + 1 < DEPTH) ph_convert(P, l + 1, ldsf); }
        }
        if (ph + 1 < ph_hi || rep + 1 < nrep) { if (ph == 0 && rep == 0) grid.sync(); else xcd_barrier(xbar); }
        if (ph == 1) for (int xs = 0; xs < XSYNC; ++xs) xcd_barrier(xbar);
        }
    }
}

#ifndef MK_MULTI
#define MK_MULTI 0
#endif
extern "C" void kernel_launch(void* const* d_in, const int* in_sizes, int n_in, void* d_out, int out_size, void* d_ws, size_t ws_size, hipStream_t stream) {
    static int grid = 0;
    if (grid == 0) {
        int dev = 0, cus = 0, per_cu = 0;
        if (n_in != 33 || ws_size < WS_END) { fprintf(stderr, "kernel_launch: unexpected n_in %d or ws_size %zu (< %zu)\n", n_in, ws_size, (size_t)WS_END); grid = -1; return; }
        hipGetDevice(&dev);
        hipDeviceGetAttribute(&cus, hipDeviceAttributeMultiprocessorCount, dev);
        if (hipFuncSetAttribute((const void*)mega, hipFuncAttributeMaxDynamicSharedMemorySize, LDS_BYTES) != hipSuccess) { fprintf(stderr, "hipFuncSetAttribute failed\n"); grid = -1; return; }
        if (hipOccupancyMaxActiveBlocksPerMultiprocessor(&per_cu, (const void*)mega, NT, LDS_BYTES) != hipSuccess || per_cu < 1) { fprintf(stderr, "occupancy query failed (%d)\n", per_cu); grid = -1; return; }
        grid = cus;
    }
    if (grid < 0) return;
    Params p{};
    for (int i = 0; i < 33; ++i) p.in[i] = (const float*)d_in[i];
    p.out = (float*)d_out; p.ws = (unsigned char*)d_ws;
#if MK_MULTI
    for (int ph = 0; ph < NPH; ++ph) { p.ph_lo = ph; p.ph_hi = ph + 1; hipLaunchKernelGGL(mega, dim3(grid), dim3(NT), LDS_BYTES, stream, p); }
#else
    if (hipMemsetAsync(d_ws, 0, 16384, stream) != hipSuccess) { fprintf(stderr, "memset failed\n"); return; }
    p.ph_lo = 0; p.ph_hi = NPH;
    void* args[] = {&p};
    hipError_t e = hipLaunchCooperativeKernel((const void*)mega, dim3(grid), dim3(NT), args, LDS_BYTES, stream);
    if (e != hipSuccess) fprintf(stderr, "cooperative launch failed: %s (grid %d)\n", hipGetErrorString(e), grid);
#endif
}
```

Before: 3.306 ms.

## Batch row passes, restage filter finalisation in LDS, and trim scan/epilogue overheads

Several unrelated micro-optimisations land at once. Row LayerNorm passes now handle four rows per wave, the filter finalisation writes into LDS and stores packed bf16 rows instead of round-tripping through a global scratch, and scan barriers become plain LDS barriers. Smaller changes include rcp-based sigmoid, a templated LoRA epilogue, register-staged weight transposes, rematerialised barrier and lane state to cut register pressure, and removal of the multi-launch path. The cost is higher register use in the row pass and small numeric differences from the approximate reciprocal and changed bf16 rounding.

```diff
diff --git a/kernel.hip b/kernel.hip
--- a/kernel.hip
+++ b/kernel.hip
@@ -37,7 +37,7 @@
 __device__ __forceinline__ unsigned cvt_pk_bf16(float lo, float hi) { const f32x2v v = {lo, hi}; const bf16x2v b = __builtin_convertvector(v, bf16x2v); return __builtin_bit_cast(unsigned, b); }
 typedef float f32x2 __attribute__((ext_vector_type(2)));
 
-__device__ __forceinline__ float sigm(float x) { return 1.f / (1.f + __expf(-x)); }
+__device__ __forceinline__ float sigm(float x) { return __builtin_amdgcn_rcpf(1.f + __expf(-x)); }
 struct EpiProj {
     static constexpr bool PERM = false, AFTER_DRAIN = false;
     float* proj; bf16_t* lact;
@@ -79,26 +79,29 @@
     static constexpr bool PERM = false, AFTER_DRAIN = false;
     float* arr0; size_t arr_stride;
     const float* w0; const float* a0;
+    template <int MODE>
+    __device__ __forceinline__ void body(const f32x4 (&acc)[2][2][4][2], float* base, const float* bptr, int row0, int col0, float bsc, bool isg) const {
+#pragma unroll
+        for (int ai = 0; ai < 2; ++ai)
+#pragma unroll
+            for (int m = 0; m < 4; ++m) { float* rowp = base + (size_t)(row0 + ai * HALF + m * 16) * 1024 + col0;
+#pragma unroll
+                for (int bj = 0; bj < 2; ++bj)
+#pragma unroll
+                    for (int n = 0; n < 2; ++n) {
+                        f32x4 v = acc[ai][bj][m][n];
+                        v = v + *(const f32x4*)(bptr + col0 + bj * HALF + n * 16) * bsc;
+#pragma unroll
+                        for (int e = 0; e < 4; ++e) { const float sg = sigm(v[e]); v[e] = MODE == 0 ? __expf(-0.6065306597126334f * sg) : (isg ? v[e] : sg); }
+                        *(f32x4*)(rowp + bj * HALF + n * 16) = v;
+                    } }
+    }
     __device__ __forceinline__ void operator()(const f32x4 (&acc)[2][2][4][2], const Unit& u, int wr, int wc, int fr, int fq) const {
         const int which = u.pn >> 2;
         const int row0 = u.pm * BM + wr * 64 + fr, col0 = (u.pn & 3) * BM + wc * 32 + 4 * fq;
         float* base = arr0 + (size_t)which * arr_stride;
-        const float* bptr = which < 2 ? w0 + which * 1024 : a0 + ((which - 2) & 1) * 1024;
-        const float bsc = which < 4 ? 1.f : 0.f;
-#pragma unroll
-        for (int ai = 0; ai < 2; ++ai)
-#pragma unroll
-            for (int m = 0; m < 4; ++m) { float* rowp = base + (size_t)(row0 + ai * HALF + m * 16) * 1024 + col0;
-#pragma unroll
-                for (int bj = 0; bj < 2; ++bj)
-#pragma unroll
-                    for (int n = 0; n < 2; ++n) {
-                        const f32x4 bvv = *(const f32x4*)(bptr + col0 + bj * HALF + n * 16);
-                        f32x4 v = acc[ai][bj][m][n] + bvv * bsc;
-#pragma unroll
-                        for (int e = 0; e < 4; ++e) { const float sg = sigm(v[e]); const float ex = __expf(-0.6065306597126334f * sg); v[e] = which < 2 ? ex : (which < 4 ? sg : v[e]); }
-                        *(f32x4*)(rowp + bj * HALF + n * 16) = v;
-                    } }
+        if (which < 2) body<0>(acc, base, w0 + which * 1024, row0, col0, 1.f, false);
+        else body<1>(acc, base, a0 + ((which - 2) & 1) * 1024, row0, col0, which < 4 ? 1.f : 0.f, which >= 4);
     }
 };
 struct EpiRes {
@@ -236,7 +239,7 @@
             }
         }
         if constexpr (ALIGN_EPI) { if (wr == 0) PG8_BAR; }
-        if constexpr (!Epi::AFTER_DRAIN) { int fr2 = fr, fq2 = fq; asm volatile("" : "+v"(fr2), "+v"(fq2)); E(acc, cur, wr, wc, fr2, fq2); S.done(cur); }
+        if constexpr (!Epi::AFTER_DRAIN) { int t2 = threadIdx.x; asm volatile("" : "+v"(t2)); const int fr2 = t2 & 15, fq2 = (t2 & 63) >> 4; E(acc, cur, wr, wc, fr2, fq2); S.done(cur); }
         if (!has_next) break;
 #pragma unroll
         for (int a = 0; a < 2; ++a)
@@ -312,7 +315,7 @@
 __device__ __forceinline__ unsigned pk2(float lo, float hi) { const f32x2_t v = {lo, hi}; const bf16x2_t b = __builtin_convertvector(v, bf16x2_t); return __builtin_bit_cast(unsigned, b); }
 __device__ __forceinline__ bf16_t f2bf(float f) { unsigned u = __float_as_uint(f); u += 0x7FFFu + ((u >> 16) & 1u); return (bf16_t)(u >> 16); }
 __device__ __forceinline__ float bf2f(unsigned short b) { return __uint_as_float(((unsigned)b) << 16); }
-__device__ __forceinline__ float sigmf(float x) { return 1.f / (1.f + __expf(-x)); }
+__device__ __forceinline__ float sigmf(float x) { return __builtin_amdgcn_rcpf(1.f + __expf(-x)); }
 
 __device__ __forceinline__ void ph_mod(CParams& P, float* lds) {
     const int tid = tid_l();
@@ -380,8 +383,11 @@
 
 __device__ __forceinline__ void transpose_item(const float* W, int K, int N, bf16_t* WT, float* scr, int item, int lane) {
     const int nblk = N / 32, kb = item / nblk, nb = item % nblk, k0 = 64 * kb, n0 = 32 * nb;
-#pragma unroll 8
-    for (int i = 0; i < 32; ++i) { const int kk = 2 * i + (lane >> 5); scr[kk * 33 + (lane & 31)] = W[(size_t)(k0 + kk) * N + n0 + (lane & 31)]; }
+    float tv[32];
+#pragma unroll
+    for (int i = 0; i < 32; ++i) { const int kk = 2 * i + (lane >> 5); tv[i] = W[(size_t)(k0 + kk) * N + n0 + (lane & 31)]; }
+#pragma unroll
+    for (int i = 0; i < 32; ++i) { const int kk = 2 * i + (lane >> 5); scr[kk * 33 + (lane & 31)] = tv[i]; }
     asm volatile("s_waitcnt lgkmcnt(0)" ::: "memory");
     const int c = lane & 7;
 #pragma unroll
@@ -406,7 +412,8 @@
         transpose_item(w2, 8192, 2048, W2, scr, r, lane);
     }
     { uint4* z = (uint4*)(WIN + (size_t)6432 * 2048); const int n16 = 224 * 2048 * 2 / 16;
-      for (int i = blockIdx.x * NT + tid_l(); i < n16; i += gridDim.x * NT) z[i] = make_uint4(0, 0, 0, 0); }
+      unsigned zz = 0u; asm volatile("" : "+v"(zz));
+      for (int i = blockIdx.x * NT + tid_l(); i < n16; i += gridDim.x * NT) z[i] = make_uint4(zz, zz, zz, zz); }
     { bf16_t* WL = (bf16_t*)(P.ws + WS_WL);
       const float* wup = P.in[9] + (size_t)l * 2 * 64 * 1024; const float* aup = P.in[11] + (size_t)l * 2 * 64 * 1024; const float* gup = P.in[13] + (size_t)l * 160 * 1024;
       for (int i = blockIdx.x * NT + tid_l(); i < NL * KL; i += gridDim.x * NT) {
@@ -418,32 +425,49 @@
       } }
 }
 
-__device__ __forceinline__ void row_pass(const float* src, float* dstX, const float* ag, const float* ab, const float* msh, const float* msc, bf16_t* hrow, int lane) {
-    f4 v[8]; float s = 0.f;
-#pragma unroll
-    for (int j = 0; j < 8; ++j) { v[j] = *(const f4*)(src + j * 256 + lane * 4); s += (v[j][0] + v[j][1]) + (v[j][2] + v[j][3]); }
+__device__ __forceinline__ void row_pass4(const float* src, float* dstX, const float* ag, const float* ab, const float* msh, const float* msc, bf16_t* hrow, int lane) {
+    f4 v[4][8]; float s[4];
+#pragma unroll
+    for (int r = 0; r < 4; ++r) {
+        s[r] = 0.f;
+#pragma unroll
+        for (int j = 0; j < 8; ++j) v[r][j] = *(const f4*)(src + (size_t)r * 2048 + j * 256 + lane * 4);
+    }
+#pragma unroll
+    for (int r = 0; r < 4; ++r)
+#pragma unroll
+        for (int j = 0; j < 8; ++j) s[r] += (v[r][j][0] + v[r][j][1]) + (v[r][j][2] + v[r][j][3]);
     if (ag) {
-        const float mean = wave_sum(s) * (1.f / 2048.f); float s2 = 0.f;
-#pragma unroll
-        for (int j = 0; j < 8; ++j) { v[j] = v[j] - mean; s2 += (v[j][0] * v[j][0] + v[j][1] * v[j][1]) + (v[j][2] * v[j][2] + v[j][3] * v[j][3]); }
-        const float rstd = rsqrtf(wave_sum(s2) * (1.f / 2048.f) + LN_EPS);
-        s = 0.f;
+        float s2[4], rstd[4];
+#pragma unroll
+        for (int r = 0; r < 4; ++r) { const float mean = wave_sum(s[r]) * (1.f / 2048.f); s2[r] = 0.f;
+#pragma unroll
+            for (int j = 0; j < 8; ++j) { v[r][j] = v[r][j] - mean; s2[r] += (v[r][j][0] * v[r][j][0] + v[r][j][1] * v[r][j][1]) + (v[r][j][2] * v[r][j][2] + v[r][j][3] * v[r][j][3]); } }
+#pragma unroll
+        for (int r = 0; r < 4; ++r) { rstd[r] = rsqrtf(wave_sum(s2[r]) * (1.f / 2048.f) + LN_EPS); s[r] = 0.f; }
 #pragma unroll
         for (int j = 0; j < 8; ++j) { const f4 g = *(const f4*)(ag + j * 256 + lane * 4), b = *(const f4*)(ab + j * 256 + lane * 4);
-            v[j] = v[j] * rstd * g + b; s += (v[j][0] + v[j][1]) + (v[j][2] + v[j][3]); }
-    }
-#pragma unroll
-    for (int j = 0; j < 8; ++j) *(f4*)(dstX + j * 256 + lane * 4) = v[j];
+#pragma unroll
+            for (int r = 0; r < 4; ++r) { v[r][j] = v[r][j] * rstd[r] * g + b; s[r] += (v[r][j][0] + v[r][j][1]) + (v[r][j][2] + v[r][j][3]); } }
+    }
+#pragma unroll
+    for (int r = 0; r < 4; ++r)
+#pragma unroll
+        for (int j = 0; j < 8; ++j) *(f4*)(dstX + (size_t)r * 2048 + j * 256 + lane * 4) = v[r][j];
     if (msh) {
-        const float mean = wave_sum(s) * (1.f / 2048.f); float s2 = 0.f;
-#pragma unroll
-        for (int j = 0; j < 8; ++j) { v[j] = v[j] - mean; s2 += (v[j][0] * v[j][0] + v[j][1] * v[j][1]) + (v[j][2] * v[j][2] + v[j][3] * v[j][3]); }
-        const float rstd = rsqrtf(wave_sum(s2) * (1.f / 2048.f) + LN_EPS);
-#pragma unroll
-        for (int j = 0; j < 8; ++j) { const f4 sh = *(const f4*)(msh + j * 256 + lane * 4), sc = *(const f4*)(msc + j * 256 + lane * 4);
-            const f4 h = v[j] * rstd * (sc + 1.f) + sh;
-            uint2 w; w.x = pk2(h[0], h[1]); w.y = pk2(h[2], h[3]);
-            *(uint2*)(hrow + j * 256 + lane * 4) = w; }
+        float s2[4], rstd[4];
+#pragma unroll
+        for (int r = 0; r < 4; ++r) { const float mean = wave_sum(s[r]) * (1.f / 2048.f); s2[r] = 0.f;
+#pragma unroll
+            for (int j = 0; j < 8; ++j) { v[r][j] = v[r][j] - mean; s2[r] += (v[r][j][0] * v[r][j][0] + v[r][j][1] * v[r][j][1]) + (v[r][j][2] * v[r][j][2] + v[r][j][3] * v[r][j][3]); } }
+#pragma unroll
+        for (int r = 0; r < 4; ++r) rstd[r] = rsqrtf(wave_sum(s2[r]) * (1.f / 2048.f) + LN_EPS);
+#pragma unroll
+        for (int j = 0; j < 8; ++j) { const f4 sh = *(const f4*)(msh + j * 256 + lane * 4), sc = *(const f4*)(msc + j * 256 + lane * 4) + 1.f;
+#pragma unroll
+            for (int r = 0; r < 4; ++r) { const f4 h = v[r][j] * rstd[r] * sc + sh;
+                uint2 w; w.x = pk2(h[0], h[1]); w.y = pk2(h[2], h[3]);
+                *(uint2*)(hrow + (size_t)r * 2048 + j * 256 + lane * 4) = w; } }
     }
 }
 __device__ __forceinline__ void ph_rowpass(CParams& P, int mode, int l) {
@@ -451,7 +475,7 @@
     const int gw = blockIdx.x * 8 + wave, ngw = gridDim.x * 8;
     const float* mod = (const float*)(P.ws + WS_MOD);
     bf16_t* H = (bf16_t*)(P.ws + WS_H);
-    for (int m = gw; m < M; m += ngw) {
+    for (int m = gw * 4; m < M; m += ngw * 4) {
         const int bidx = m < 4096 ? 0 : 1 + ((m - 4096) >> 10);
         const float* src; const float* ag = nullptr; const float* ab = nullptr; const float* msh = nullptr; const float* msc = nullptr;
         float* dst = P.out + (size_t)m * 2048;
@@ -461,17 +485,18 @@
             msh = mod + (size_t)(l * 5 + bidx) * 12288 + 3 * 2048; msc = msh + 2048; }
         else { src = dst; ag = P.in[29] + l * 2048; ab = P.in[30] + l * 2048;
             if (l + 1 < DEPTH) { msh = mod + (size_t)((l + 1) * 5 + bidx) * 12288; msc = msh + 2048; } }
-        row_pass(src, dst, ag, ab, msh, msc, H + (size_t)m * 2048, lane);
+        row_pass4(src, dst, ag, ab, msh, msc, H + (size_t)m * 2048, lane);
     }
 }
 
 __device__ __forceinline__ void ph_filt_final(CParams& P, float* lds) {
-    const int tid = tid_l(); const int cl = tid & 31, ps = tid >> 5;
-    float* red = lds;
-    for (int item = blockIdx.x; item < 256; item += gridDim.x) {
-        const int cgp = item & 31, o = (item >> 5) & 1, ss = (item >> 6) & 1, l = item >> 7;
-        const int L = ss ? 1024 : 256, GL = 2 * L + 16;
-        const int c = cgp * 32 + cl;
+    const int tid = tid_l(); const int cl = tid & 15, ps = tid >> 4;
+    for (int it = blockIdx.x; it < 512; it += gridDim.x) {
+        const int ss = it < 256 ? 1 : 0; const int item = it & 255;
+        const int cgp = item & 63, o = (item >> 6) & 1, l = item >> 7;
+        const int L = ss ? 1024 : 256, GRL = 2 * L + 8, RS = 2 * L + 1;
+        float* buf = lds; float* red = lds + 16 * 2049; float* invs = red + 512;
+        const int c = cgp * 16 + cl;
         const float* h2 = (const float*)(P.ws + WS_FH2) + ((size_t)l * 1280 + (ss ? 256 : 0)) * 64;
         const float* w3 = P.in[23] + (size_t)l * 64 * 4096;
         float wf[64], wb[64];
@@ -479,9 +504,8 @@
         for (int j = 0; j < 64; ++j) { wf[j] = w3[(size_t)j * 4096 + (o * 2 + 0) * 1024 + c]; wb[j] = w3[(size_t)j * 4096 + (o * 2 + 1) * 1024 + c]; }
         const float st = (float)c / 1023.f;
         const float delta = fabsf(-3.0701134573253943f * (1.f - st) + -15.350567286626972f * st);
-        float* gg = (float*)(P.ws + WS_FILT) + (size_t)l * (FILT_CTX_PER + FILT_LAT_PER) + (ss ? FILT_CTX_PER : 0) + ((size_t)o * 1024 + c) * GL;
         float asum = 0.f;
-        for (int p = ps; p < L; p += 16) {
+        for (int p = ps; p < L; p += 32) {
             const float* hp = h2 + (size_t)p * 64;
             float af = 0.f, ab = 0.f;
 #pragma unroll
@@ -492,23 +516,25 @@
             const float dec = expf(-t * delta);
             af *= dec; ab *= dec;
             asum += fabsf(af) + fabsf(ab);
-            gg[p + L + 7] = af;
-            if (p > 0) gg[L + 7 - p] = ab;
-        }
-        if (ps == 0) { for (int x = 0; x < 8; ++x) gg[x] = 0.f; for (int x = 2 * L + 7; x < GL; ++x) gg[x] = 0.f; }
-        red[ps * 32 + cl] = asum;
+            buf[cl * RS + (L - 1 - p)] = af;
+            if (p > 0) buf[cl * RS + (L - 1 + p)] = ab;
+        }
+        red[ps * 16 + cl] = asum;
         __syncthreads();
-        float tot = 0.f;
-#pragma unroll
-        for (int g = 0; g < 16; ++g) tot += red[g * 32 + cl];
-        const float inv = 1.f / tot;
+        if (tid < 16) { float tot = 0.f;
+#pragma unroll
+            for (int g = 0; g < 32; ++g) tot += red[g * 16 + tid];
+            invs[tid] = 1.f / tot; }
         __syncthreads();
-        bf16_t* gr = (bf16_t*)(P.ws + WS_FILTB) + (size_t)l * FILTB_PER + (ss ? FILTB_CTX : 0) + ((size_t)o * 1024 + c) * (2 * L + 8);
-        for (int p = ps; p < L; p += 16) {
-            gr[L - 1 - p] = f2bf(gg[p + L + 7] * inv);
-            if (p > 0) gr[L - 1 + p] = f2bf(gg[L + 7 - p] * inv);
-        }
-        if (ps == 0) { for (int x = 2 * L - 1; x < 2 * L + 8; ++x) gr[x] = 0; }
+        bf16_t* gr = (bf16_t*)(P.ws + WS_FILTB) + (size_t)l * FILTB_PER + (ss ? FILTB_CTX : 0) + ((size_t)o * 1024 + cgp * 16) * GRL;
+        const int half = GRL / 2;
+        for (int idx = tid; idx < 16 * half; idx += NT) {
+            const int cc = idx / half, x = (idx % half) * 2;
+            const float iv = invs[cc];
+            const float v0 = x < 2 * L - 1 ? buf[cc * RS + x] * iv : 0.f, v1 = x + 1 < 2 * L - 1 ? buf[cc * RS + x + 1] * iv : 0.f;
+            *(unsigned*)(gr + (size_t)cc * GRL + x) = pk2(v0, v1);
+        }
+        __syncthreads();
     }
 }
 
@@ -648,12 +674,15 @@
 }
 typedef float f32x8 __attribute__((ext_vector_type(8)));
 struct RawH { f32x16 w; f32x8 r, k, v, kk, a; };
-__device__ __forceinline__ void prep_load(RawH& R, const float* RW, int d, int hf, int mrow0, int mstep, int colx) {
-#pragma unroll
-    for (int t = 0; t < 16; ++t) R.w[t] = RW[(4 + d) * AS + (size_t)(mrow0 + mstep * t) * 1024 + colx];
-#pragma unroll
-    for (int j = 0; j < 8; ++j) { const size_t off = (size_t)(mrow0 + mstep * (8 * hf + j)) * 1024 + colx;
-        R.r[j] = RW[off]; R.k[j] = RW[AS + off]; R.v[j] = RW[2 * AS + off]; R.kk[j] = RW[3 * AS + off]; R.a[j] = RW[(6 + d) * AS + off]; }
+__device__ __forceinline__ void prep_load(RawH& R, const float* RW, int d, int hf, int mrow0, int mstep, unsigned colx) {
+    const float* wb = RW + (size_t)(4 + d) * AS;
+#pragma unroll
+    for (int t = 0; t < 16; ++t) { const float* rp = wb + (size_t)(unsigned)(mrow0 + mstep * t) * 1024; R.w[t] = rp[colx]; }
+    const float* ab = RW + (size_t)(6 + d) * AS;
+#pragma unroll
+    for (int j = 0; j < 8; ++j) { const size_t ro = (size_t)(unsigned)(mrow0 + mstep * (8 * hf + j)) * 1024;
+        const float* p0 = RW + ro; const float* p1 = RW + AS + ro; const float* p2 = RW + 2 * AS + ro; const float* p3 = RW + 3 * AS + ro; const float* p4 = ab + ro;
+        R.r[j] = p0[colx]; R.k[j] = p1[colx]; R.v[j] = p2[colx]; R.kk[j] = p3[colx]; R.a[j] = p4[colx]; }
 }
 __device__ __forceinline__ void prep_proc(const RawH& R, unsigned char* buf, int hf, float ka, int lane) {
     float G = 1.f;
@@ -667,14 +696,14 @@
 #pragma unroll
     for (int j = 0; j < 8; ++j) {
         const int t = 8 * hf + j;
-        *(bf16_t*)(buf + SC_KQ + t * 144 + lane * 2) = f2bf(R.kk[j] * G);
+        *(bf16_t*)(buf + SC_KQ + t * 144 + lane * 2) = (bf16_t)pk2(R.kk[j] * G, 0.f);
         G *= hf ? R.w[8 + j] : R.w[j];
-        *(bf16_t*)(buf + SC_RQ + t * 144 + lane * 2) = f2bf(R.r[j] * G);
+        *(bf16_t*)(buf + SC_RQ + t * 144 + lane * 2) = (bf16_t)pk2(R.r[j] * G, 0.f);
         const float iG = __builtin_amdgcn_rcpf(G);
         const float kd = R.k[j] * (1.f + (R.a[j] - 1.f) * ka), bb = R.kk[j] * R.a[j];
         kdi[j] = kd * iG; bdi[j] = bb * iG;
-        *(bf16_t*)(buf + SC_KD + t * 144 + lane * 2) = f2bf(kdi[j]);
-        *(bf16_t*)(buf + SC_BD + t * 144 + lane * 2) = f2bf(bdi[j]);
+        *(bf16_t*)(buf + SC_KD + t * 144 + lane * 2) = (bf16_t)pk2(kdi[j], 0.f);
+        *(bf16_t*)(buf + SC_BD + t * 144 + lane * 2) = (bf16_t)pk2(bdi[j], 0.f);
     }
     uint4 o1, o2, o3;
     o1.x = pk2(kdi[0] * GC, kdi[1] * GC); o1.y = pk2(kdi[2] * GC, kdi[3] * GC); o1.z = pk2(kdi[4] * GC, kdi[5] * GC); o1.w = pk2(kdi[6] * GC, kdi[7] * GC);
@@ -685,6 +714,7 @@
     *(uint4*)(buf + SC_VT + lane * 32 + hf * 16) = o3;
     if (hf) *(float*)(buf + SC_GC + lane * 4) = GC;
 }
+__device__ __forceinline__ void lds_barrier() { asm volatile("s_waitcnt lgkmcnt(0)" ::: "memory"); __builtin_amdgcn_s_barrier(); asm volatile("" ::: "memory"); }
 __device__ __forceinline__ void scan_item(CParams& P, int l, float* ldsf, int type, int b, int h) {
     unsigned char* lds = (unsigned char*)ldsf;
     const int tid = tid_l(), lane = tid & 63, wave = __builtin_amdgcn_readfirstlane(tid >> 6);
@@ -705,35 +735,35 @@
             for (int kt = 0; kt < 4; ++kt)
 #pragma unroll
                 for (int vt = 0; vt < 4; ++vt) H[kt][vt] = (f4){0.f, 0.f, 0.f, 0.f}; }
-        __syncthreads();
+        lds_barrier();
         for (int c = 0; c < NCH; ++c) {
             chain_chunk(cbuf + (c & 1) * SC_BUF, H, gO, mfirst + mstep * 16 * c, mstep, lane);
-            __syncthreads();
+            lds_barrier();
         }
         if (type == 1) { float* so = P.out + OUT_STATE + ((((size_t)b * 2 + l) * 2 + d) * 16 + h) * 4096;
 #pragma unroll
             for (int kt = 0; kt < 4; ++kt)
 #pragma unroll
                 for (int vt = 0; vt < 4; ++vt) *(f4*)(so + (16 * vt + r) * 64 + 16 * kt + 4 * g) = H[kt][vt]; }
-    } else if (wave < 6) {
-        const int d = (wave - 2) >> 1, hf = (wave - 2) & 1; const int mstep = d ? -1 : 1; const int mfirst = mbase + (d ? L - 1 : 0);
+    } else if (wave != 4 && wave != 5) {
+        const int d = wave & 1, hf = wave >> 2; const int mstep = d ? -1 : 1; const int mfirst = mbase + (d ? L - 1 : 0);
         unsigned char* cbuf = lds + d * 2 * SC_BUF;
         const float* RW = (const float*)(P.ws + WS_RW);
-        const int colx = h * 64 + lane;
+        const unsigned colx = (unsigned)(h * 64 + lane);
         const float ka = P.in[15][l * 1024 + colx];
         RawH RA, RB;
         prep_load(RA, RW, d, hf, mfirst, mstep, colx);
         for (int c = 0; c < NCH; c += 2) {
             prep_load(RB, RW, d, hf, mfirst + mstep * 16 * (c + 1), mstep, colx);
             prep_proc(RA, cbuf, hf, ka, lane);
-            __syncthreads();
+            lds_barrier();
             if (c + 2 < NCH) prep_load(RA, RW, d, hf, mfirst + mstep * 16 * (c + 2), mstep, colx);
             prep_proc(RB, cbuf + SC_BUF, hf, ka, lane);
-            __syncthreads();
-        }
-        __syncthreads();
+            lds_barrier();
+        }
+        lds_barrier();
     } else {
-        for (int c = 0; c <= NCH; ++c) __syncthreads();
+        for (int c = 0; c <= NCH; ++c) lds_barrier();
     }
 }
 
@@ -762,9 +792,10 @@
     const int c0 = cp2 * 2; const int mbase = LAT ? 4096 : 0;
     bf16_t* HT = (bf16_t*)(P.ws + WS_HT);
     const bf16_t* filtb = (const bf16_t*)(P.ws + WS_FILTB) + (size_t)l * FILTB_PER + (LAT ? FILTB_CTX : 0);
+    unsigned zz = 0u; asm volatile("" : "+v"(zz));
     for (int idx = tid; idx < 2 * NB * 56; idx += NT) { const int row = idx / 56, q = idx % 56;
         const int off = row * ROWL + (q < 28 ? q * 8 : 224 + L + (q - 28) * 8);
-        *(uint4*)(sU + off) = make_uint4(0, 0, 0, 0); *(uint4*)(sZ + off) = make_uint4(0, 0, 0, 0); }
+        *(uint4*)(sU + off) = make_uint4(zz, zz, zz, zz); *(uint4*)(sZ + off) = make_uint4(zz, zz, zz, zz); }
     for (int idx = tid; idx < 2 * 512; idx += NT) { const int ch = idx >> 9, q = idx & 511;
         const uint4 v = *(const uint4*)(HT + (size_t)(c0 + ch) * M + mbase + 8 * q);
         const int b = (8 * q) / L, t = (8 * q) % L; *(uint4*)(sU + (ch * NB + b) * ROWL + 224 + t) = v; }
@@ -951,22 +982,29 @@
 #ifndef XSYNC
 #define XSYNC 0
 #endif
+__device__ __forceinline__ XcdBarrier make_bar(unsigned char* lds_raw) {
+    CParams* kp = (CParams*)__builtin_amdgcn_kernarg_segment_ptr(); asm volatile("" : "+s"(kp));
+    XcdBarrier b; b.bar = (unsigned*)kp->ws; b.x = xb_xcc_id(); b.st = (volatile LAS unsigned*)(lds_raw + (LDS_BYTES - 16)); return b;
+}
 __global__ void __launch_bounds__(NT, 2) mega(Params Pv) {
     extern __shared__ __attribute__((aligned(16))) unsigned char lds_raw[];
-    cg::grid_group grid = cg::this_grid();
-    float* ldsf = (float*)lds_raw;
-    PG8_LAS unsigned char* ldsg = (PG8_LAS unsigned char*)lds_raw;
-    const int G = gridDim.x, bid = blockIdx.x;
-    const int ph_lo = Pv.ph_lo, ph_hi = Pv.ph_hi;
-    volatile LAS unsigned* xst = (volatile LAS unsigned*)(lds_raw + (LDS_BYTES - 16));
-    if (threadIdx.x == 0) { xst[0] = 0u; xst[1] = 0u; }
-    __syncthreads();
-    XcdBarrier xbar = xcd_barrier_post((unsigned*)Pv.ws, xst);
-    for (int ph = ph_lo; ph < ph_hi; ++ph) {
+    { volatile LAS unsigned* xst = (volatile LAS unsigned*)(lds_raw + (LDS_BYTES - 16));
+      if (threadIdx.x == 0) { xst[0] = 0u; xst[1] = 0u; }
+      __syncthreads();
+      (void)xcd_barrier_post((unsigned*)Pv.ws, xst); }
+#pragma unroll 1
+    for (int ph = 0; ph < NPH; ++ph) {
+#if DUPM
         const int nrep = (ph >= 2 && ((DUPM >> ((ph - 2) % 9)) & 1)) ? 2 : ((ph < 2 && ((DUPM >> (10 + ph)) & 1)) ? 2 : 1);
         for (int rep = 0; rep < nrep; ++rep) {
+#else
+        {
+#endif
         CParams* kp = (CParams*)__builtin_amdgcn_kernarg_segment_ptr(); asm volatile("" : "+s"(kp));
         CParams& P = *kp;
+        float* ldsf = (float*)lds_raw;
+        PG8_LAS unsigned char* ldsg = (PG8_LAS unsigned char*)lds_raw;
+        const int G = gridDim.x, bid = blockIdx.x;
         if (ph == 0 && (PHM & 1)) { ph_mod(P, ldsf); ph_filt_hidden(P); __syncthreads(); ph_convert(P, 0, ldsf); }
         else if (ph == 1 && (PHM & 2)) { ph_rowpass(P, 0, 0); ph_filt_final(P, ldsf); }
         else {
@@ -995,8 +1033,12 @@
                 pg8::gemm_phase<pg8::EpiRelu2, pg8::StaticOrder, true, true>(ldsg, g, S, E);
             } else if (PHM & 512) { ph_rowpass(P, 2, l); if (l + 1 < DEPTH) ph_convert(P, l + 1, ldsf); }
         }
-        if (ph + 1 < ph_hi || rep + 1 < nrep) { if (ph == 0 && rep == 0) grid.sync(); else xcd_barrier(xbar); }
-        if (ph == 1) for (int xs = 0; xs < XSYNC; ++xs) xcd_barrier(xbar);
+#if DUPM
+        if (ph + 1 < NPH || rep + 1 < nrep) { if (ph == 0 && rep == 0) cg::this_grid().sync(); else xcd_barrier(make_bar(lds_raw)); }
+#else
+        if (ph + 1 < NPH) { if (ph == 0) cg::this_grid().sync(); else xcd_barrier(make_bar(lds_raw)); }
+#endif
+        if (ph == 1) for (int xs = 0; xs < XSYNC; ++xs) xcd_barrier(make_bar(lds_raw));
         }
     }
 }
@@ -1019,13 +1061,9 @@
     Params p{};
     for (int i = 0; i < 33; ++i) p.in[i] = (const float*)d_in[i];
     p.out = (float*)d_out; p.ws = (unsigned char*)d_ws;
-#if MK_MULTI
-    for (int ph = 0; ph < NPH; ++ph) { p.ph_lo = ph; p.ph_hi = ph + 1; hipLaunchKernelGGL(mega, dim3(grid), dim3(NT), LDS_BYTES, stream, p); }
-#else
     if (hipMemsetAsync(d_ws, 0, 16384, stream) != hipSuccess) { fprintf(stderr, "memset failed\n"); return; }
     p.ph_lo = 0; p.ph_hi = NPH;
     void* args[] = {&p};
     hipError_t e = hipLaunchCooperativeKernel((const void*)mega, dim3(grid), dim3(NT), args, LDS_BYTES, stream);
     if (e != hipSuccess) fprintf(stderr, "cooperative launch failed: %s (grid %d)\n", hipGetErrorString(e), grid);
-#endif
-}
+}
```

Measured after the change: 3.022 ms. 1.09x faster.
